# Optimization experiments

Measured on AMD Instinct MI355X. Metric: run time of the kernel, lower is better.

## Reference

```python
"""Hybrid bidirectional RWKV-7 / GLA diffusion backbone: one inference step running DEPTH layers for two request groups that share the same weights.

Each layer: adaLN-modulated RMSNorm -> parallel head groups (RWKV-7 group + GLA group) from ONE combined input projection, concatenated into ONE output projection -> gated residual add -> adaLN-modulated RMSNorm -> squared-ReLU MLP -> gated residual add. One final RMSNorm.

Inputs:
  x_prompt (BATCH, SEQ, D_MODEL)            context tokens of new requests (group i)
  x_sample (DEC_BATCH, DEC_SEQ, D_MODEL)    noisy latent tokens, row-major grid of width GRID_W (group ii)
  c        (DEC_BATCH, D_MODEL)             conditioning vectors of group ii
  state_rwkv_fwd, state_rwkv_bwd (DEC_BATCH, DEPTH, RWKV_HEADS, RWKV_HEAD_DIM, RWKV_HEAD_DIM)  final context RWKV-7 states [value, key]
  state_gla_fwd,  state_gla_bwd  (DEC_BATCH, DEPTH, GLA_HEADS, GLA_KEY_DIM, GLA_VAL_DIM)        final context GLA states [key, value]
  c_ctx (D_MODEL,) learned constant conditioning of context tokens, followed by per-layer weights.
Output tuple:
  (y_prompt (BATCH, SEQ, D_MODEL),
   y_sample (DEC_BATCH, DEC_SEQ, D_MODEL),
   new_state_rwkv_fwd (BATCH, DEPTH, RWKV_HEADS, RWKV_HEAD_DIM, RWKV_HEAD_DIM),
   new_state_rwkv_bwd (BATCH, DEPTH, RWKV_HEADS, RWKV_HEAD_DIM, RWKV_HEAD_DIM),
   new_state_gla_fwd  (BATCH, DEPTH, GLA_HEADS, GLA_KEY_DIM, GLA_VAL_DIM),
   new_state_gla_bwd  (BATCH, DEPTH, GLA_HEADS, GLA_KEY_DIM, GLA_VAL_DIM))
"""
import jax, jax.numpy as jnp
from jax import lax

D_MODEL = 1024
BATCH = 16
SEQ = 256
DEPTH = 1
DEC_BATCH = 4
DEC_SEQ = 2048

GRID_W = 64
RWKV_HEAD_DIM = 64
RWKV_WIDTH = D_MODEL // 2
RWKV_HEADS = RWKV_WIDTH // RWKV_HEAD_DIM
GLA_HEADS = 4
GLA_V_WIDTH = D_MODEL // 2
GLA_VAL_DIM = GLA_V_WIDTH // GLA_HEADS
GLA_QK_WIDTH = GLA_V_WIDTH // 2
GLA_KEY_DIM = GLA_QK_WIDTH // GLA_HEADS
GLA_CHUNK = 32
GLA_GATE_RANK = 16
GLA_GATE_NORMALIZER = 16.0
DECAY_LORA = 64
AAA_LORA = 64
GATE_LORA = 128
D_FF = 4 * D_MODEL
IN_WIDTH = 3 * RWKV_WIDTH + 2 * GLA_QK_WIDTH + 2 * GLA_V_WIDTH
MIX_WIDTH = RWKV_WIDTH + GLA_V_WIDTH
N_MOD = 6
RMS_EPS = 1e-6
LNX_EPS = 64e-5
GLA_NORM_EPS = 1e-5


def _rmsnorm(x, g, eps=RMS_EPS):
    xf = x.astype(jnp.float32)
    y = xf * lax.rsqrt(jnp.mean(xf * xf, axis=-1, keepdims=True) + eps)
    return (y * g.astype(jnp.float32)).astype(x.dtype)


def _shift_seq(x):
    xp = jnp.pad(x, ((0, 0), (1, 1), (0, 0)))
    return 0.5 * (xp[:, :-2] + xp[:, 2:])


def _shift_grid(x):
    b, l, ch = x.shape
    rows = l // GRID_W
    g = jnp.pad(x.reshape(b, rows, GRID_W, ch), ((0, 0), (1, 1), (1, 1), (0, 0)))
    nb = g[:, :-2, 1:-1] + g[:, 2:, 1:-1] + g[:, 1:-1, :-2] + g[:, 1:-1, 2:]
    return (0.25 * nb).reshape(b, l, ch)


def _flip(t):
    return jnp.flip(t, axis=1)


def _rwkv7_scan(r, w, k, v, kk, a, s0):
    def step(s, inp):
        r_t, w_t, k_t, v_t, kk_t, a_t = inp
        sa = jnp.einsum('bhij,bhj->bhi', s, -kk_t)
        s = (s * w_t[:, :, None, :] + sa[..., None] * (kk_t * a_t)[:, :, None, :]
             + v_t[..., None] * k_t[:, :, None, :])
        return s, jnp.einsum('bhij,bhj->bhi', s, r_t)
    xs = tuple(jnp.swapaxes(t, 0, 1) for t in (r, w, k, v, kk, a))
    s_fin, ys = lax.scan(step, s0, xs)
    return jnp.swapaxes(ys, 0, 1), s_fin


def _gla_chunked(q, k, v, log_a, s0):
    b, l, h, _ = q.shape
    n = l // GLA_CHUNK

    def chunks(t):
        return t.reshape(b, n, GLA_CHUNK, h, t.shape[-1]).transpose(0, 1, 3, 2, 4)

    q, k, v, log_a = chunks(q), chunks(k), chunks(v), chunks(log_a)
    cum = jnp.cumsum(log_a, axis=3)
    causal = jnp.tril(jnp.ones((GLA_CHUNK, GLA_CHUNK), dtype=bool))[:, :, None]
    diff = cum[..., :, None, :] - cum[..., None, :, :]
    decay = jnp.where(causal, jnp.exp(jnp.where(causal, diff, 0.0)), 0.0)
    att = jnp.sum(q[..., :, None, :] * k[..., None, :, :] * decay, axis=-1)
    o_intra = jnp.einsum('bnhij,bnhjv->bnhiv', att, v)
    last = cum[..., -1:, :]
    q_in = q * jnp.exp(cum)
    k_in = k * jnp.exp(last - cum)
    g_last = jnp.exp(last[..., 0, :])

    def step(s, inp):
        qc, kc, vc, gc = inp
        o = jnp.einsum('bhck,bhkv->bhcv', qc, s)
        s = gc[..., None] * s + jnp.einsum('bhck,bhcv->bhkv', kc, vc)
        return s, o

    xs = tuple(jnp.moveaxis(t, 1, 0) for t in (q_in, k_in, v, g_last))
    s_fin, o_inter = lax.scan(step, s0, xs)
    o = o_intra + jnp.moveaxis(o_inter, 0, 1)
    return o.transpose(0, 1, 3, 2, 4).reshape(b, l, h, v.shape[-1]), s_fin


def _mixer(h, shift, s_rf, s_rb, s_gf, s_gb, p):
    f32 = jnp.float32
    b, l, _ = h.shape
    R = RWKV_WIDTH
    proj = h @ p['w_in']
    rkv, gq, gkey, gv, gg = jnp.split(
        proj, [3 * R, 3 * R + GLA_QK_WIDTH, 3 * R + 2 * GLA_QK_WIDTH,
               3 * R + 2 * GLA_QK_WIDTH + GLA_V_WIDTH], axis=-1)

    rkv = rkv + p['mu_rkv'] * (shift(rkv) - rkv)
    r, k, v = jnp.split(rkv, 3, axis=-1)
    dh = shift(h) - h
    xw = h + p['mu_wag'][0] * dh
    xa = h + p['mu_wag'][1] * dh
    xg = h + p['mu_wag'][2] * dh

    def heads(t):
        return t.astype(f32).reshape(b, l, RWKV_HEADS, RWKV_HEAD_DIM)

    rh, kh, vh = heads(r), heads(k), heads(v)
    kk = kh * p['k_k'].astype(f32).reshape(RWKV_HEADS, RWKV_HEAD_DIM)
    kk = kk * lax.rsqrt(jnp.maximum(jnp.sum(kk * kk, axis=-1, keepdims=True), 1e-12))
    k_a = p['k_a'].astype(f32).reshape(RWKV_HEADS, RWKV_HEAD_DIM)

    def dir_inputs(d):
        z = (p['w0'][d] + jnp.tanh(xw @ p['w1'][d]) @ p['w2'][d]).astype(f32)
        wh = heads(jnp.exp(-jnp.exp(-jax.nn.softplus(-z) - 0.5)))
        ah = heads(jax.nn.sigmoid(p['a0'][d] + (xa @ p['a1'][d]) @ p['a2'][d]))
        kd = kh * (1.0 + (ah - 1.0) * k_a)
        return wh, ah, kd

    w_f, a_f, kd_f = dir_inputs(0)
    w_b, a_b, kd_b = dir_inputs(1)
    y_f, srf = _rwkv7_scan(rh, w_f, kd_f, vh, kk, a_f, s_rf.astype(f32))
    y_b, srb = _rwkv7_scan(_flip(rh), _flip(w_b), _flip(kd_b), _flip(vh), _flip(kk), _flip(a_b),
                           s_rb.astype(f32))
    y = y_f + _flip(y_b)
    mu = jnp.mean(y, axis=-1, keepdims=True)
    var = jnp.mean(jnp.square(y - mu), axis=-1, keepdims=True)
    yn = ((y - mu) * lax.rsqrt(var + LNX_EPS)).reshape(b, l, R)
    yn = yn * p['lnx_g'].astype(f32) + p['lnx_b'].astype(f32)
    bonus = (jnp.sum(rh * (kd_f + kd_b) * p['r_k'].astype(f32), axis=-1, keepdims=True) * vh).reshape(b, l, R)
    gate = (jax.nn.sigmoid(xg @ p['g1']) @ p['g2']).astype(f32)
    rwkv_out = (yn + bonus) * gate

    def gheads(t, dim):
        return t.astype(f32).reshape(b, l, GLA_HEADS, dim)

    q = gheads(gq, GLA_KEY_DIM) * (GLA_KEY_DIM ** -0.5)
    kg = gheads(gkey, GLA_KEY_DIM)
    vg = gheads(gv, GLA_VAL_DIM)

    def log_gate(d):
        logits = ((h @ p['gk1'][d]) @ p['gk2'][d] + p['gk_b'][d]).astype(f32)
        return gheads(jax.nn.log_sigmoid(logits), GLA_KEY_DIM) / GLA_GATE_NORMALIZER

    o_f, sgf = _gla_chunked(q, kg, vg, log_gate(0), s_gf.astype(f32))
    o_b, sgb = _gla_chunked(_flip(q), _flip(kg), _flip(vg), _flip(log_gate(1)), s_gb.astype(f32))
    o = o_f + _flip(o_b)
    o = (o * lax.rsqrt(jnp.mean(o * o, axis=-1, keepdims=True) + GLA_NORM_EPS)
         * p['gla_norm_g'].astype(f32) * jax.nn.silu(gheads(gg, GLA_VAL_DIM)))
    gla_out = o.reshape(b, l, GLA_V_WIDTH)

    out = jnp.concatenate([rwkv_out, gla_out], axis=-1).astype(h.dtype) @ p['w_out']
    return out, (srf, srb, sgf, sgb)


def _block(x, mod, shift, states, p):
    sh1, sc1, gt1, sh2, sc2, gt2 = jnp.split(mod, N_MOD, axis=-1)
    h = _rmsnorm(x, p['norm1_g']) * (1.0 + sc1) + sh1
    o, new_states = _mixer(h, shift, states[0], states[1], states[2], states[3], p)
    x = x + gt1 * o
    h = _rmsnorm(x, p['norm2_g']) * (1.0 + sc2) + sh2
    f = jnp.square(jax.nn.relu(h @ p['mlp_w1'])) @ p['mlp_w2']
    x = x + gt2 * f
    return x, new_states


def setup_inputs(seed: int = 0) -> dict:
    key = jax.random.key(seed)
    ks = iter(jax.random.split(key, 48))

    def nrm(shape, scale):
        return scale * jax.random.normal(next(ks), shape, jnp.float32)

    def unif(shape, lo, hi):
        return jax.random.uniform(next(ks), shape, jnp.float32, lo, hi)

    D = D_MODEL
    R = RWKV_WIDTH
    L = DEPTH
    return {
        'x_prompt': nrm((BATCH, SEQ, D), 1.0),
        'x_sample': nrm((DEC_BATCH, DEC_SEQ, D), 1.0),
        'c': nrm((DEC_BATCH, D), 1.0),
        'state_rwkv_fwd': nrm((DEC_BATCH, L, RWKV_HEADS, RWKV_HEAD_DIM, RWKV_HEAD_DIM), 0.5),
        'state_rwkv_bwd': nrm((DEC_BATCH, L, RWKV_HEADS, RWKV_HEAD_DIM, RWKV_HEAD_DIM), 0.5),
        'state_gla_fwd': nrm((DEC_BATCH, L, GLA_HEADS, GLA_KEY_DIM, GLA_VAL_DIM), 0.5),
        'state_gla_bwd': nrm((DEC_BATCH, L, GLA_HEADS, GLA_KEY_DIM, GLA_VAL_DIM), 0.5),
        'c_ctx': nrm((D,), 1.0),
        'ada_w': nrm((L, D, N_MOD * D), 0.3 * D ** -0.5),
        'ada_b': nrm((L, N_MOD * D), 0.02),
        'norm1_g': 1.0 + nrm((L, D), 0.01),
        'norm2_g': 1.0 + nrm((L, D), 0.01),
        'w_in': nrm((L, D, IN_WIDTH), D ** -0.5),
        'rwkv_mu_rkv': unif((L, 3 * R), 0.2, 0.8),
        'rwkv_mu_wag': unif((L, 3, D), 0.2, 0.8),
        'rwkv_w0': nrm((L, 2, R), 0.5) - 0.5,
        'rwkv_w1': nrm((L, 2, D, DECAY_LORA), D ** -0.5),
        'rwkv_w2': nrm((L, 2, DECAY_LORA, R), 0.3 * DECAY_LORA ** -0.5),
        'rwkv_a0': nrm((L, 2, R), 0.1),
        'rwkv_a1': nrm((L, 2, D, AAA_LORA), D ** -0.5),
        'rwkv_a2': nrm((L, 2, AAA_LORA, R), 0.3 * AAA_LORA ** -0.5),
        'rwkv_g1': nrm((L, D, GATE_LORA), D ** -0.5),
        'rwkv_g2': nrm((L, GATE_LORA, R), GATE_LORA ** -0.5),
        'rwkv_k_k': 0.85 + nrm((L, R), 0.05),
        'rwkv_k_a': 1.0 + nrm((L, R), 0.05),
        'rwkv_r_k': nrm((L, RWKV_HEADS, RWKV_HEAD_DIM), 0.1),
        'rwkv_lnx_g': 1.0 + nrm((L, R), 0.01),
        'rwkv_lnx_b': nrm((L, R), 0.01),
        'gla_gk1': nrm((L, 2, D, GLA_GATE_RANK), D ** -0.5),
        'gla_gk2': nrm((L, 2, GLA_GATE_RANK, GLA_QK_WIDTH), GLA_GATE_RANK ** -0.5),
        'gla_gk_b': nrm((L, 2, GLA_QK_WIDTH), 0.5) + 1.0,
        'gla_norm_g': 1.0 + nrm((L, GLA_VAL_DIM), 0.01),
        'w_out': nrm((L, MIX_WIDTH, D), MIX_WIDTH ** -0.5),
        'mlp_w1': nrm((L, D, D_FF), D ** -0.5),
        'mlp_w2': nrm((L, D_FF, D), D_FF ** -0.5),
        'final_norm_g': 1.0 + nrm((D,), 0.01),
    }


def reference(x_prompt, x_sample, c, state_rwkv_fwd, state_rwkv_bwd, state_gla_fwd, state_gla_bwd,
              c_ctx, ada_w, ada_b, norm1_g, norm2_g, w_in, rwkv_mu_rkv, rwkv_mu_wag,
              rwkv_w0, rwkv_w1, rwkv_w2, rwkv_a0, rwkv_a1, rwkv_a2, rwkv_g1, rwkv_g2,
              rwkv_k_k, rwkv_k_a, rwkv_r_k, rwkv_lnx_g, rwkv_lnx_b,
              gla_gk1, gla_gk2, gla_gk_b, gla_norm_g, w_out, mlp_w1, mlp_w2, final_norm_g):
    f32 = jnp.float32
    nb = x_prompt.shape[0]
    zr = jnp.zeros((nb, RWKV_HEADS, RWKV_HEAD_DIM, RWKV_HEAD_DIM), f32)
    zg = jnp.zeros((nb, GLA_HEADS, GLA_KEY_DIM, GLA_VAL_DIM), f32)
    ctx_cond = jax.nn.silu(c_ctx)
    lat_cond = jax.nn.silu(c)
    xp, xs = x_prompt, x_sample
    new_rf, new_rb, new_gf, new_gb = [], [], [], []
    for layer in range(DEPTH):
        p = {
            'norm1_g': norm1_g[layer], 'norm2_g': norm2_g[layer], 'w_in': w_in[layer],
            'mu_rkv': rwkv_mu_rkv[layer], 'mu_wag': rwkv_mu_wag[layer],
            'w0': rwkv_w0[layer], 'w1': rwkv_w1[layer], 'w2': rwkv_w2[layer],
            'a0': rwkv_a0[layer], 'a1': rwkv_a1[layer], 'a2': rwkv_a2[layer],
            'g1': rwkv_g1[layer], 'g2': rwkv_g2[layer],
            'k_k': rwkv_k_k[layer], 'k_a': rwkv_k_a[layer], 'r_k': rwkv_r_k[layer],
            'lnx_g': rwkv_lnx_g[layer], 'lnx_b': rwkv_lnx_b[layer],
            'gk1': gla_gk1[layer], 'gk2': gla_gk2[layer], 'gk_b': gla_gk_b[layer],
            'gla_norm_g': gla_norm_g[layer], 'w_out': w_out[layer],
            'mlp_w1': mlp_w1[layer], 'mlp_w2': mlp_w2[layer],
        }
        mod_ctx = (ctx_cond @ ada_w[layer] + ada_b[layer])[None, None, :]
        mod_lat = (lat_cond @ ada_w[layer] + ada_b[layer])[:, None, :]
        xp, (srf, srb, sgf, sgb) = _block(xp, mod_ctx, _shift_seq, (zr, zr, zg, zg), p)
        new_rf.append(srf)
        new_rb.append(srb)
        new_gf.append(sgf)
        new_gb.append(sgb)
        xs, _ = _block(xs, mod_lat, _shift_grid,
                       (state_rwkv_fwd[:, layer], state_rwkv_bwd[:, layer],
                        state_gla_fwd[:, layer], state_gla_bwd[:, layer]), p)
    y_prompt = _rmsnorm(xp, final_norm_g)
    y_sample = _rmsnorm(xs, final_norm_g)
    new_state_rwkv_fwd = jnp.stack(new_rf, axis=1).astype(x_prompt.dtype)
    new_state_rwkv_bwd = jnp.stack(new_rb, axis=1).astype(x_prompt.dtype)
    new_state_gla_fwd = jnp.stack(new_gf, axis=1).astype(x_prompt.dtype)
    new_state_gla_bwd = jnp.stack(new_gb, axis=1).astype(x_prompt.dtype)
    return (y_prompt, y_sample, new_state_rwkv_fwd, new_state_rwkv_bwd, new_state_gla_fwd, new_state_gla_bwd)
```

## Files before the change

kernel.hip:

```cpp
#include <hip/hip_runtime.h>
#include <stdint.h>
#include <cstdio>

typedef unsigned short bf16_t;
typedef short bf16x8 __attribute__((ext_vector_type(8)));
typedef float f32x4 __attribute__((ext_vector_type(4)));

constexpr int D = 1024, NB_P = 16, L_P = 256, NB_S = 4, L_S = 2048;
constexpr int M_P = NB_P * L_P, M_S = NB_S * L_S, M = M_P + M_S;
constexpr int RW = 512, NH = 8, HD = 64, GH = 4, GKD = 64, GVD = 128, GQK = 256;
constexpr int FF = 4096, N1 = 4096, LA = 3072, NMOD = 6 * D;
constexpr int GRID_W = 64, NGRP = M / 16;
constexpr int C_GQ = 1536, C_GK = 1792, C_GV = 2048, C_GG = 2560, C_GATE = 2048;

constexpr size_t MiB = 1u << 20;
constexpr size_t WS_WC1T = 1 * MiB, WS_WOT = 9 * MiB, WS_W1T = 11 * MiB, WS_W2T = 19 * MiB;
constexpr size_t WS_MOD = 27 * MiB;
constexpr size_t WS_XN = 29 * MiB;
constexpr size_t WS_PROJ = 53 * MiB;
constexpr size_t WS_R1 = 149 * MiB;
constexpr size_t WS_RA = 149 * MiB, WS_RR = 173 * MiB, WS_RBK = 197 * MiB, WS_RGC = 245 * MiB, WS_GGC = 248 * MiB, WS_GATT = 249 * MiB + 512 * 1024;
constexpr size_t WS_GQ = 29 * MiB, WS_GKT = 41 * MiB, WS_RV = 11 * MiB;
constexpr size_t DO_BG = 0, DO_RSM = 12 * MiB, DO_GV = 36 * MiB;

__device__ __forceinline__ unsigned f2bf(float f) { unsigned u = __builtin_bit_cast(unsigned, f); return (u + 0x7fffu + ((u >> 16) & 1u)) >> 16; }
__device__ __forceinline__ float bf2f(bf16_t h) { return __builtin_bit_cast(float, (unsigned)h << 16); }
__device__ __forceinline__ float sigmoidf_(float x) { return 1.f / (1.f + __expf(-x)); }
__device__ __forceinline__ float log_sigmoidf_(float x) { return fminf(x, 0.f) - log1pf(__expf(-fabsf(x))); }

struct Tok { int b, t, L, base, modi; bool sample; };
__device__ __forceinline__ Tok tok_of(int m) {
    Tok k;
    if (m < M_P) { k.b = m / L_P; k.t = m % L_P; k.L = L_P; k.base = k.b * L_P; k.modi = 0; k.sample = false; }
    else { int q = m - M_P; k.b = q / L_S; k.t = q % L_S; k.L = L_S; k.base = M_P + k.b * L_S; k.modi = 1 + k.b; k.sample = true; }
    return k;
}
struct Nb { int n0, n1, n2, n3; float wgt; };
__device__ __forceinline__ Nb shift_nb(const Tok& k) {
    Nb r; r.n0 = r.n1 = r.n2 = r.n3 = -1;
    if (!k.sample) { r.wgt = 0.5f; if (k.t > 0) r.n0 = k.base + k.t - 1; if (k.t < k.L - 1) r.n1 = k.base + k.t + 1; }
    else { r.wgt = 0.25f; const int row = k.t / GRID_W, col = k.t % GRID_W;
        if (row > 0) r.n0 = k.base + k.t - GRID_W; if (row < L_S / GRID_W - 1) r.n1 = k.base + k.t + GRID_W;
        if (col > 0) r.n2 = k.base + k.t - 1; if (col < GRID_W - 1) r.n3 = k.base + k.t + 1; }
    return r;
}

#define LAS __attribute__((address_space(3)))
namespace pg8 {
#define PG8_LAS __attribute__((address_space(3)))
typedef unsigned short bf16_t;
typedef short bf16x8 __attribute__((ext_vector_type(8)));
typedef float f32x4 __attribute__((ext_vector_type(4)));
typedef unsigned u32x4 __attribute__((ext_vector_type(4)));
constexpr int BM = 256, BK = 64, HALF = 128, HTB = HALF * BK * 2  , STAGE_BYTES = 8 * HTB, NXCD = 8, WGM = 8;

__host__ __device__ __forceinline__ int lds_byte(int r, int c) { const int st = (r >> 4) * 2 + (c >> 5), rr = r & 15, cc = c & 31, ob = rr * 64 + cc * 2; return st * 1024 + (ob ^ (((ob >> 9) & 1) << 5)); }
__host__ __device__ __forceinline__ void stage_rc(int b, int& R, int& C) { const int st = b / 1024, sb = b % 1024, swz = sb ^ (((sb >> 9) & 1) << 5); R = (st >> 1) * 16 + swz / 64; C = (st & 1) * 32 + (swz % 64) / 2; }
__host__ __device__ __forceinline__ int perm32(int rho) { const int n = rho >> 4, i = rho & 15; return 8 * (i >> 2) + 4 * n + (i & 3); }

struct Unit { int pm, pn; };
struct Gemm { const bf16_t* A; const bf16_t* Bt; int M, N, K; };

struct StaticOrder {
    int nM, nN, nwg, G, c;
    __host__ __device__ void init(int M, int N, int G_, int c_) { nM = M / BM; nN = N / BM; nwg = nM * nN; G = G_; c = c_; }
    __host__ __device__ bool next(int i, Unit& u) const {
        const long L = (long)i * G + c; if (L >= nwg) return false;
        int wgid = (int)L; { const int q = nwg / NXCD, r = nwg % NXCD, xcd = wgid % NXCD, off = wgid / NXCD; wgid = (xcd < r ? xcd * (q + 1) : r * (q + 1) + (xcd - r) * q) + off; }
        const int nig = WGM * nN, gid = wgid / nig, fm = gid * WGM, gsz = (nM - fm) < WGM ? (nM - fm) : WGM;
        u.pm = fm + ((wgid % nig) % gsz); u.pn = (wgid % nig) / gsz; return true;
    }
    __device__ __forceinline__ void a_ready(const Unit&) const {}
    __device__ __forceinline__ void done(const Unit&) const {}
};

typedef float cvt_f32x2 __attribute__((ext_vector_type(2))); typedef __bf16 cvt_bf16x2 __attribute__((ext_vector_type(2)));
__device__ __forceinline__ unsigned cvt_pk_bf16(float lo, float hi) { const cvt_f32x2 v = {lo, hi}; const cvt_bf16x2 b = __builtin_convertvector(v, cvt_bf16x2); return __builtin_bit_cast(unsigned, b); }
typedef float f32x2 __attribute__((ext_vector_type(2)));
template <int ACT  > struct EpiBf16 {
    static constexpr bool PERM = true, AFTER_DRAIN = false;
    bf16_t* O; int ldc;
    __device__ __forceinline__ void operator()(const f32x4 (&acc)[2][2][4][2], const Unit& u, int wr, int wc, int fr, int fq) const {
        const int row0 = u.pm * BM + wr * 64 + fr; const int col0 = u.pn * BM + wc * 32 + 8 * fq;
#pragma unroll
        for (int ai = 0; ai < 2; ++ai)
#pragma unroll
            for (int m = 0; m < 4; ++m) { bf16_t* rowp = O + (size_t)(row0 + ai * HALF + m * 16) * ldc + col0;
#pragma unroll
                for (int bj = 0; bj < 2; ++bj) { f32x4 v0 = acc[ai][bj][m][0], v1 = acc[ai][bj][m][1];
                    if (ACT == 2) {
#pragma unroll
                        for (int q = 0; q < 4; ++q) { const float a = fmaxf(v0[q], 0.f), b = fmaxf(v1[q], 0.f); v0[q] = a * a; v1[q] = b * b; } }
                    u32x4 w; w.x = cvt_pk_bf16(v0[0], v0[1]); w.y = cvt_pk_bf16(v0[2], v0[3]); w.z = cvt_pk_bf16(v1[0], v1[1]); w.w = cvt_pk_bf16(v1[2], v1[3]);
                    *(u32x4*)(rowp + bj * HALF) = w; } }
    }
};
struct EpiGateRes {
    static constexpr bool PERM = false, AFTER_DRAIN = false;
    const float* xa; const float* xb; int split; float* out; const float* mod; int gate_off;
    __device__ __forceinline__ void operator()(const f32x4 (&acc)[2][2][4][2], const Unit& u, int wr, int wc, int fr, int fq) const {
        const int row0 = u.pm * BM + wr * 64 + fr, col0 = u.pn * BM + wc * 32 + 4 * fq;
        const int modi = u.pm < 16 ? 0 : 1 + ((u.pm - 16) >> 3);
        const float* g = mod + (size_t)modi * 6144 + gate_off + col0;
        f32x4 gv[2][2];
#pragma unroll
        for (int bj = 0; bj < 2; ++bj)
#pragma unroll
            for (int n = 0; n < 2; ++n) gv[bj][n] = *(const f32x4*)(g + bj * HALF + n * 16);
#pragma unroll
        for (int ai = 0; ai < 2; ++ai)
#pragma unroll
            for (int m = 0; m < 4; ++m) { const int row = row0 + ai * HALF + m * 16;
                const float* bp = (row < split ? xa + (size_t)row * 1024 : xb + (size_t)(row - split) * 1024) + col0; float* op = out + (size_t)row * 1024 + col0;
#pragma unroll
                for (int bj = 0; bj < 2; ++bj)
#pragma unroll
                    for (int n = 0; n < 2; ++n) { const f32x4 bs = *(const f32x4*)(bp + bj * HALF + n * 16); *(f32x4*)(op + bj * HALF + n * 16) = bs + gv[bj][n] * acc[ai][bj][m][n]; } }
    }
};
template <class Epi, class Sched, bool ALIGN_EPI = false, bool SP2 = false>
__device__ __forceinline__ void gemm_phase(PG8_LAS unsigned char* lds, const Gemm g, const Sched& S, const Epi& E) {
    const int tid = threadIdx.x, wid = __builtin_amdgcn_readfirstlane(tid >> 6), lane = tid & 63, wr = wid >> 2, wc = wid & 3, fr = lane & 15, fq = lane >> 4;
    const int K = g.K, nt = K / BK;
    unsigned voffA[2], voffB[2];
#pragma unroll
    for (int i = 0; i < 2; ++i) { int R, C; stage_rc(tid * 16 + i * 8192, R, C); const int Rb = Epi::PERM ? ((R & ~31) + perm32(R & 31)) : R;
        voffA[i] = (unsigned)(R * K + C) * 2u; voffB[i] = (unsigned)(Rb * K + C) * 2u; }
    const size_t kstep = (size_t)(BK * 2);
    const size_t hstep = (size_t)HALF * K * 2;
    const size_t tstep = 2 * hstep;
    const unsigned ldsw = (unsigned)wid * 1024u;
    const int aoff = lds_byte(wr * 64 + fr, fq * 8), boff = lds_byte(wc * 32 + fr, fq * 8);
#define PG8_SA(b, h) (((b) * 2 + (h)) * HTB)
#define PG8_SB(b, h) ((4 + (b) * 2 + (h)) * HTB)
#define PG8_STAGE(bufoff, gbase, voff) do { _Pragma("unroll") for (int _i = 0; _i < 2; ++_i) \
        __builtin_amdgcn_global_load_lds((const unsigned*)((const char*)(gbase) + (voff)[_i]), (PG8_LAS unsigned*)(lds + (bufoff) + ldsw + _i * 8192), 16, 0, 0); } while (0)
#define PG8_LDA(dst, b, h) do { _Pragma("unroll") for (int m = 0; m < 4; ++m) _Pragma("unroll") for (int k = 0; k < 2; ++k) dst[m][k] = *(const PG8_LAS bf16x8*)(lds + PG8_SA(b, h) + aoff + m * 2048 + k * 1024); } while (0)
#define PG8_LDB(dst, b, h) do { _Pragma("unroll") for (int n = 0; n < 2; ++n) _Pragma("unroll") for (int k = 0; k < 2; ++k) dst[n][k] = *(const PG8_LAS bf16x8*)(lds + PG8_SB(b, h) + boff + n * 2048 + k * 1024); } while (0)
#define PG8_MMA(ai, bj, At, Bt) do { __builtin_amdgcn_s_setprio(1); _Pragma("unroll") for (int m = 0; m < 4; ++m) _Pragma("unroll") for (int n = 0; n < 2; ++n) _Pragma("unroll") for (int k = 0; k < 2; ++k) \
        acc[ai][bj][m][n] = __builtin_amdgcn_mfma_f32_16x16x32_bf16(Bt[n][k], At[m][k], acc[ai][bj][m][n], 0, 0, 0); __builtin_amdgcn_s_setprio(0); } while (0)
#define PG8_WAIT_V(n) asm volatile("s_waitcnt vmcnt(" #n ")" ::: "memory")
#define PG8_WAIT_L(n) asm volatile("s_waitcnt lgkmcnt(" #n ")" ::: "memory")
#define PG8_BAR __builtin_amdgcn_s_barrier()
#define PG8_SCHED __builtin_amdgcn_sched_barrier(0)
    Unit cur, nxt; int ui = 0;
    if (!S.next(0, cur)) return;
    f32x4 acc[2][2][4][2];
#pragma unroll
    for (int a = 0; a < 2; ++a)
#pragma unroll
        for (int b = 0; b < 2; ++b)
#pragma unroll
            for (int m = 0; m < 4; ++m)
#pragma unroll
                for (int n = 0; n < 2; ++n) acc[a][b][m][n] = (f32x4){0.f, 0.f, 0.f, 0.f};
    bf16x8 At[4][2], B0[2][2], B1[2][2];
    const char* cA = (const char*)g.A + (size_t)cur.pm * tstep; const char* cB = (const char*)g.Bt + (size_t)cur.pn * tstep;
    S.a_ready(cur);
    if constexpr (SP2) {
        PG8_STAGE(PG8_SB(0, 0), cB, voffB); PG8_STAGE(PG8_SB(0, 1), cB + hstep, voffB); PG8_STAGE(PG8_SA(0, 0), cA, voffA); PG8_STAGE(PG8_SA(0, 1), cA + hstep, voffA);
        if (wr == 1) PG8_BAR;
        PG8_WAIT_V(2); PG8_BAR;
        PG8_STAGE(PG8_SB(1, 0), cB + kstep, voffB); PG8_STAGE(PG8_SA(1, 0), cA + kstep, voffA); PG8_STAGE(PG8_SB(1, 1), cB + hstep + kstep, voffB);
        PG8_WAIT_V(6); PG8_BAR;
    } else {
        PG8_STAGE(PG8_SB(0, 0), cB, voffB); PG8_STAGE(PG8_SA(0, 0), cA, voffA); PG8_STAGE(PG8_SB(0, 1), cB + hstep, voffB); PG8_STAGE(PG8_SA(0, 1), cA + hstep, voffA);
        if (wr == 1) PG8_BAR;
        PG8_WAIT_V(4); PG8_BAR;
        PG8_STAGE(PG8_SB(1, 0), cB + kstep, voffB); PG8_STAGE(PG8_SA(1, 0), cA + kstep, voffA); PG8_STAGE(PG8_SB(1, 1), cB + hstep + kstep, voffB);
        PG8_WAIT_V(6); PG8_BAR;
    }
    for (;;) {
        const bool has_next = S.next(ui + 1, nxt);
        const char* nA = has_next ? (const char*)g.A + (size_t)nxt.pm * tstep : cA; const char* nB = has_next ? (const char*)g.Bt + (size_t)nxt.pn * tstep : cB;
        for (int t = 0; t < nt; t += 2) {
            const bool last = (t == nt - 2);
            const char* a1 = cA + (size_t)(t + 1) * kstep;
            const char* a2 = last ? nA : cA + (size_t)(t + 2) * kstep; const char* b2 = last ? nB : cB + (size_t)(t + 2) * kstep;
            const char* a3 = a2 + kstep; const char* b3 = b2 + kstep;
            if (last && has_next) S.a_ready(nxt);
            if constexpr (SP2) {
            PG8_LDB(B0, 0, 0); PG8_LDB(B1, 0, 1); PG8_SCHED; PG8_LDA(At, 0, 0); PG8_STAGE(PG8_SA(1, 1), a1 + hstep, voffA);
            PG8_WAIT_V(8); PG8_WAIT_L(0); PG8_BAR; PG8_MMA(0, 0, At, B0); PG8_MMA(0, 1, At, B1); PG8_BAR; PG8_SCHED;
            PG8_LDA(At, 0, 1); PG8_STAGE(PG8_SB(0, 0), b2, voffB); PG8_STAGE(PG8_SB(0, 1), b2 + hstep, voffB); PG8_STAGE(PG8_SA(0, 0), a2, voffA);
            PG8_WAIT_V(8); PG8_WAIT_L(0); PG8_BAR; PG8_MMA(1, 0, At, B0); PG8_MMA(1, 1, At, B1); PG8_BAR; PG8_SCHED;
            PG8_LDB(B0, 1, 0); PG8_LDB(B1, 1, 1); PG8_SCHED; PG8_LDA(At, 1, 0); PG8_STAGE(PG8_SA(0, 1), a2 + hstep, voffA);
            PG8_WAIT_V(8); PG8_WAIT_L(0); PG8_BAR; PG8_MMA(0, 0, At, B0); PG8_MMA(0, 1, At, B1); PG8_BAR; PG8_SCHED;
            PG8_LDA(At, 1, 1); PG8_STAGE(PG8_SB(1, 0), b3, voffB); PG8_STAGE(PG8_SB(1, 1), b3 + hstep, voffB); PG8_STAGE(PG8_SA(1, 0), a3, voffA);
            PG8_WAIT_V(8); PG8_WAIT_L(0); PG8_BAR; PG8_MMA(1, 0, At, B0); PG8_MMA(1, 1, At, B1); PG8_BAR; PG8_SCHED;
            } else {
            PG8_LDB(B0, 0, 0); PG8_SCHED; PG8_LDA(At, 0, 0); PG8_STAGE(PG8_SA(1, 1), a1 + hstep, voffA);
            PG8_WAIT_L(8); PG8_BAR; PG8_WAIT_L(0); PG8_MMA(0, 0, At, B0); PG8_BAR; PG8_SCHED;
            PG8_LDB(B1, 0, 1); PG8_STAGE(PG8_SB(0, 0), b2, voffB);
            PG8_BAR; PG8_WAIT_L(0); PG8_MMA(0, 1, At, B1); PG8_BAR;
            PG8_LDA(At, 0, 1); PG8_STAGE(PG8_SA(0, 0), a2, voffA);
            PG8_BAR; PG8_WAIT_L(0); PG8_MMA(1, 0, At, B0); PG8_BAR; PG8_SCHED;
            PG8_STAGE(PG8_SB(0, 1), b2 + hstep, voffB);
            PG8_WAIT_V(6); PG8_BAR; PG8_MMA(1, 1, At, B1); PG8_BAR;
            PG8_LDB(B0, 1, 0); PG8_SCHED; PG8_LDA(At, 1, 0); PG8_STAGE(PG8_SA(0, 1), a2 + hstep, voffA);
            PG8_WAIT_L(8); PG8_BAR; PG8_WAIT_L(0); PG8_MMA(0, 0, At, B0); PG8_BAR; PG8_SCHED;
            PG8_LDB(B1, 1, 1); PG8_STAGE(PG8_SB(1, 0), b3, voffB);
            PG8_BAR; PG8_WAIT_L(0); PG8_MMA(0, 1, At, B1); PG8_BAR;
            PG8_LDA(At, 1, 1); PG8_STAGE(PG8_SA(1, 0), a3, voffA);
            PG8_BAR; PG8_WAIT_L(0); PG8_MMA(1, 0, At, B0); PG8_BAR; PG8_SCHED;
            PG8_STAGE(PG8_SB(1, 1), b3 + hstep, voffB);
            PG8_WAIT_V(6); PG8_BAR; PG8_MMA(1, 1, At, B1); PG8_BAR;
            }
        }
        if constexpr (ALIGN_EPI) { if (wr == 0) PG8_BAR; }
        if constexpr (!Epi::AFTER_DRAIN) { E(acc, cur, wr, wc, fr, fq); S.done(cur); }
        if (!has_next) break;
#pragma unroll
        for (int a = 0; a < 2; ++a)
#pragma unroll
            for (int b = 0; b < 2; ++b)
#pragma unroll
                for (int m = 0; m < 4; ++m)
#pragma unroll
                    for (int n = 0; n < 2; ++n) acc[a][b][m][n] = (f32x4){0.f, 0.f, 0.f, 0.f};
        cur = nxt; cA = nA; cB = nB; ++ui;
        if constexpr (ALIGN_EPI) { if (wr == 1) PG8_BAR; }
    }
    PG8_WAIT_V(0);
    if constexpr (!ALIGN_EPI) { if (wr == 0) PG8_BAR; }
    PG8_BAR;
    if constexpr (Epi::AFTER_DRAIN) { E.fused(acc, cur, wr, wc, fr, fq, lds, wid, lane); S.done(cur); }
#undef PG8_SA
#undef PG8_SB
#undef PG8_STAGE
#undef PG8_LDA
#undef PG8_LDB
#undef PG8_MMA
#undef PG8_WAIT_V
#undef PG8_WAIT_L
#undef PG8_BAR
#undef PG8_SCHED
}
}
#define XB_TMO      128
#define XB_XCNT(j)  (256  + 64 * (j))
#define XB_XSUB(j)  (1280 + 64 * (j))
#define XB_XGEN(j)  (2304 + 64 * (j))
#define XB_TOP      3328
#define XB_TOPGEN   3392
#define XCD_BAR_WORDS 3456
#define XB_SPIN_CAP (1u << 18)

__device__ __forceinline__ unsigned xb_ld(unsigned* p)              { return __hip_atomic_load(p, __ATOMIC_RELAXED, __HIP_MEMORY_SCOPE_AGENT); }
__device__ __forceinline__ unsigned xb_add(unsigned* p, unsigned v) { return __hip_atomic_fetch_add(p, v, __ATOMIC_RELAXED, __HIP_MEMORY_SCOPE_AGENT); }
__device__ __forceinline__ unsigned xb_xcc_id() { return (unsigned)__builtin_amdgcn_s_getreg((3 << 11) | 20) & 0xFu; }
#define XB_SPIN(cond, bar) do { unsigned _sp = 0; while (cond) { __builtin_amdgcn_s_sleep(1); \
    if ((++_sp & 255u) == 0u) { if (xb_ld(&(bar)[XB_TMO])) break; if (_sp > XB_SPIN_CAP) { atomicAdd(&(bar)[XB_TMO], 1u); break; } } } } while (0)

struct XcdBarrier {
    unsigned* bar; unsigned x;
    volatile LAS unsigned* st;
};

__device__ __forceinline__ XcdBarrier xcd_barrier_post(unsigned* bar, volatile LAS unsigned* st) {
    XcdBarrier b; b.bar = bar; b.x = xb_xcc_id(); b.st = st;
    if (threadIdx.x == 0) (void)xb_add(&bar[XB_XCNT(b.x)], 1u);
    return b;
}
__device__ __forceinline__ void xcd_barrier_complete(unsigned* bar, unsigned x, unsigned& nloc, unsigned& nx) {
    const unsigned G = gridDim.x * gridDim.y * gridDim.z;
    unsigned sum, cnt, mine, sp = 0u;
    for (;;) {
        sum = 0u; cnt = 0u; mine = 0u;
#pragma unroll
        for (unsigned j = 0; j < 16; ++j) { const unsigned c = xb_ld(&bar[XB_XCNT(j)]); sum += c; cnt += (c > 0u) ? 1u : 0u; mine = (j == x) ? c : mine; }
        if (sum == G) break;
        __builtin_amdgcn_s_sleep(1);
        if ((++sp & 255u) == 0u) { if (xb_ld(&bar[XB_TMO])) break; if (sp > XB_SPIN_CAP) { atomicAdd(&bar[XB_TMO], 1u); break; } }
    }
    nloc = mine > 0u ? mine : 1u; nx = cnt > 0u ? cnt : 1u;
}

__device__ __forceinline__ void xcd_barrier(const XcdBarrier& b) {
    asm volatile("s_waitcnt vmcnt(0)" ::: "memory");
    __syncthreads();
    if (threadIdx.x == 0) {
        unsigned* bar = b.bar;
        __builtin_amdgcn_s_waitcnt(0);
        unsigned nloc = b.st[0], nx = b.st[1];
        if (nloc == 0u) { xcd_barrier_complete(bar, b.x, nloc, nx); b.st[0] = nloc; b.st[1] = nx; }
        const unsigned old = xb_add(&bar[XB_XSUB(b.x)], 1u);
        const unsigned gen = old / nloc;
        if (old + 1u == (gen + 1u) * nloc) {
            __builtin_amdgcn_fence(__ATOMIC_RELEASE, "agent");
            asm volatile("s_waitcnt vmcnt(0)" ::: "memory");
            const unsigned og = xb_add(&bar[XB_TOP], 1u);
            const unsigned tg = og / nx;
            if (og + 1u == (tg + 1u) * nx) xb_add(&bar[XB_TOPGEN], 1u);
            else XB_SPIN(xb_ld(&bar[XB_TOPGEN]) == tg, bar);
            __builtin_amdgcn_fence(__ATOMIC_ACQUIRE, "agent");
            xb_add(&bar[XB_XGEN(b.x)], 1u);
            asm volatile("s_waitcnt vmcnt(0)" ::: "memory");
        } else {
            XB_SPIN(xb_ld(&bar[XB_XGEN(b.x)]) == gen, bar);
            __builtin_amdgcn_fence(__ATOMIC_ACQUIRE, "agent");
            asm volatile("s_waitcnt vmcnt(0)" ::: "memory");
        }
    }
    __syncthreads();
}

constexpr int NWAVES = 8;
constexpr int RING_BYTES = 131072, LDSCTL_OFF = RING_BYTES, MISC_OFF = LDSCTL_OFF + 320, LDS_BYTES = 147456;
constexpr size_t CTL_ZERO_BYTES = 1 * MiB;
constexpr int CW_BAR = 4096;
constexpr size_t WS_MODP = WS_MOD + 256 * 1024;
constexpr size_t WS_LW2T = 28 * MiB, WS_LA2T = WS_LW2T + 128 * 1024, WS_LG2T = WS_LW2T + 256 * 1024, WS_LGK2T = WS_LW2T + 384 * 1024;
#define LDS_WAIT() asm volatile("s_waitcnt lgkmcnt(0)" ::: "memory")
#define VM_WAIT() asm volatile("s_waitcnt vmcnt(0)" ::: "memory")
typedef unsigned v4u __attribute__((ext_vector_type(4)));
typedef unsigned u32x4_t __attribute__((ext_vector_type(4)));
__device__ __forceinline__ unsigned pk2(float lo, float hi) { return f2bf(lo) | (f2bf(hi) << 16); }
__device__ __forceinline__ float wave_sum(float v) {
#pragma unroll
    for (int o = 1; o < 64; o <<= 1) v += __shfl_xor(v, o);
    return v;
}

struct SrcPlain { const float* W; int N; __device__ __forceinline__ float operator()(int k, int n) const { return W[(size_t)k * N + n]; } };
struct SrcFold { const float *mu_wag, *w1, *a1, *g1, *gk1;
    __device__ __forceinline__ float operator()(int k, int j) const {
        float v = 0.f;
        if (j < 768) { const int part = j >> 7, c = j & 127, which = part % 3; const bool bpart = part >= 3;
            const float mu = mu_wag[which * D + k], f = bpart ? mu : 1.f - mu; float w;
            if (which == 0) w = w1[((size_t)(c >> 6) * D + k) * 64 + (c & 63)];
            else if (which == 1) w = a1[((size_t)(c >> 6) * D + k) * 64 + (c & 63)];
            else w = g1[(size_t)k * 128 + c];
            v = f * w;
        } else if (j < 800) { const int c = j - 768; v = gk1[((size_t)(c >> 4) * D + k) * 16 + (c & 15)]; }
        return v; } };
template <class Src> __device__ __forceinline__ void p0_transpose_item(const Src& src, int K, int nblk, bf16_t* WT, int row_off, LAS float* scr, int item, int lane) {
    const int kb = item / nblk, nb = item % nblk, k0 = 64 * kb, n0 = 32 * nb;
#pragma unroll 8
    for (int i = 0; i < 32; ++i) { const int kk = 2 * i + (lane >> 5); scr[kk * 33 + (lane & 31)] = src(k0 + kk, n0 + (lane & 31)); }
    LDS_WAIT(); asm volatile("" ::: "memory");
    const int c = lane & 7;
#pragma unroll
    for (int j = 0; j < 4; ++j) { const int n = (lane >> 3) + 8 * j; const LAS float* s = scr + (8 * c) * 33 + n;
        v4u o; o.x = pk2(s[0 * 33], s[1 * 33]); o.y = pk2(s[2 * 33], s[3 * 33]); o.z = pk2(s[4 * 33], s[5 * 33]); o.w = pk2(s[6 * 33], s[7 * 33]);
        *(v4u*)(WT + (size_t)(row_off + n0 + n) * K + k0 + 8 * c) = o; }
    LDS_WAIT(); asm volatile("" ::: "memory");
}
__device__ __forceinline__ void p0_mod_task(const float* c, const float* c_ctx, const float* ada_w, float* MODP, LAS float* scr, int task, int lane) {
    const int cg = task >> 2, ks = task & 3, col = cg * 64 + lane, k0 = ks * 256;
    for (int e = lane; e < 5 * 256; e += 64) { const int b = e >> 8, kk = e & 255; const float x = (b == 0 ? c_ctx : c + (size_t)(b - 1) * D)[k0 + kk]; scr[kk * 8 + b] = x * sigmoidf_(x); }
    LDS_WAIT(); asm volatile("" ::: "memory");
    float a0 = 0.f, a1 = 0.f, a2 = 0.f, a3 = 0.f, a4 = 0.f;
    const float* wp = ada_w + (size_t)k0 * NMOD + col;
#pragma unroll 8
    for (int kk = 0; kk < 256; ++kk) { const float w = wp[(size_t)kk * NMOD]; const f32x4 t = *(const LAS f32x4*)(scr + kk * 8); const float t4 = scr[kk * 8 + 4];
        a0 += t.x * w; a1 += t.y * w; a2 += t.z * w; a3 += t.w * w; a4 += t4 * w; }
    float* o = MODP + (size_t)(ks * 5) * NMOD + col;
    o[0] = a0; o[NMOD] = a1; o[2 * NMOD] = a2; o[3 * NMOD] = a3; o[4 * NMOD] = a4;
    LDS_WAIT(); asm volatile("" ::: "memory");
}
__device__ __forceinline__ void norm_row_bf16(const float* xrow, bf16_t* orow, const LAS float* tg, const LAS float* ts, int lane) {
    const f32x4* xr = (const f32x4*)xrow + lane;
    f32x4 v[4]; float s = 0.f;
#pragma unroll
    for (int j = 0; j < 4; ++j) { v[j] = xr[64 * j]; s += (v[j].x * v[j].x + v[j].y * v[j].y) + (v[j].z * v[j].z + v[j].w * v[j].w); }
    const float rs = rsqrtf(wave_sum(s) * (1.f / D) + 1e-6f);
    unsigned long long* o8 = (unsigned long long*)orow + lane;
#pragma unroll
    for (int j = 0; j < 4; ++j) { const f32x4 g = *(const LAS f32x4*)(tg + 4 * lane + 256 * j), sh = *(const LAS f32x4*)(ts + 4 * lane + 256 * j);
        const f32x4 y = v[j] * rs * g + sh; o8[64 * j] = (unsigned long long)pk2(y.x, y.y) | ((unsigned long long)pk2(y.z, y.w) << 32); }
}


typedef unsigned u32x2 __attribute__((ext_vector_type(2)));
typedef float f32x2_t __attribute__((ext_vector_type(2))); typedef __bf16 bf16x2_t __attribute__((ext_vector_type(2)));
__device__ __forceinline__ unsigned cvtpk(float lo, float hi) { const f32x2_t v = {lo, hi}; const bf16x2_t b = __builtin_convertvector(v, bf16x2_t); return __builtin_bit_cast(unsigned, b); }
__device__ __forceinline__ u32x2 tr_read4(LAS const unsigned char* p) {
    typedef short v4i16_t __attribute__((ext_vector_type(4)));
    return __builtin_bit_cast(u32x2, __builtin_amdgcn_ds_read_tr16_b64_v4i16((LAS v4i16_t*)p));
}
__device__ __forceinline__ bf16x8 frag_lo(u32x2 lo) { const u32x4_t v = {lo.x, lo.y, 0u, 0u}; return __builtin_bit_cast(bf16x8, v); }
__device__ __forceinline__ bf16x8 frag_2(u32x2 lo, u32x2 hi) { const u32x4_t v = {lo.x, lo.y, hi.x, hi.y}; return __builtin_bit_cast(bf16x8, v); }
__device__ __forceinline__ f32x4 bf4_to_f32(u32x2 v) { f32x4 o; o[0] = __builtin_bit_cast(float, v.x << 16); o[1] = __builtin_bit_cast(float, v.x & 0xffff0000u); o[2] = __builtin_bit_cast(float, v.y << 16); o[3] = __builtin_bit_cast(float, v.y & 0xffff0000u); return o; }
__device__ __forceinline__ u32x2 f32_to_bf4(f32x4 v) { u32x2 o; o.x = cvtpk(v[0], v[1]); o.y = cvtpk(v[2], v[3]); return o; }
__device__ __forceinline__ float fast_tanh(float x) { return 1.f - 2.f / (__expf(2.f * x) + 1.f); }
#define MFMA16(a, b, c) __builtin_amdgcn_mfma_f32_16x16x32_bf16((a), (b), (c), 0, 0, 0)
__device__ __forceinline__ float row_prefix(float x, int n) {
#pragma unroll
    for (int dl = 1; dl < 16; dl <<= 1) { const float t = __shfl_up(x, dl, 16); if (n >= dl) x += t; }
    return x;
}
__device__ __forceinline__ float row_last(float x, int lane) { return __shfl(x, lane | 15); }
__device__ __forceinline__ f32x4 row_mirror4(f32x4 v) { f32x4 o; o[0] = __shfl_xor(v[0], 15); o[1] = __shfl_xor(v[1], 15); o[2] = __shfl_xor(v[2], 15); o[3] = __shfl_xor(v[3], 15); return o; }
__device__ __forceinline__ f32x4 exp4(f32x4 v) { f32x4 o; o[0] = __expf(v[0]); o[1] = __expf(v[1]); o[2] = __expf(v[2]); o[3] = __expf(v[3]); return o; }

constexpr int LORA_RS = 848;
constexpr int TS = 144;
struct NbPtr { const bf16_t *p0, *p1, *p2, *p3; float w0, w1, w2, w3; };
__device__ __forceinline__ NbPtr nb_ptrs(const bf16_t* proj, int m) {
    const Tok k = tok_of(m); const Nb nb = shift_nb(k); NbPtr r; const bf16_t* own = proj + (size_t)m * N1;
    r.p0 = nb.n0 >= 0 ? proj + (size_t)nb.n0 * N1 : own; r.w0 = nb.n0 >= 0 ? nb.wgt : 0.f;
    r.p1 = nb.n1 >= 0 ? proj + (size_t)nb.n1 * N1 : own; r.w1 = nb.n1 >= 0 ? nb.wgt : 0.f;
    r.p2 = nb.n2 >= 0 ? proj + (size_t)nb.n2 * N1 : own; r.w2 = nb.n2 >= 0 ? nb.wgt : 0.f;
    r.p3 = nb.n3 >= 0 ? proj + (size_t)nb.n3 * N1 : own; r.w3 = nb.n3 >= 0 ? nb.wgt : 0.f;
    return r;
}
__device__ __forceinline__ void stageA_lora(int g, const bf16_t* proj, LAS unsigned char* lora, int tid) {
    const int tau = tid >> 5, c5 = tid & 31, m = g * 16 + tau; const bool sample = m >= M_P;
    const NbPtr P = nb_ptrs(proj, m);
    const bf16_t* row = proj + (size_t)m * N1 + LA + c5;
    const bf16_t *q0 = P.p0 + LA + 384 + c5, *q1 = P.p1 + LA + 384 + c5, *q2 = P.p2 + LA + 384 + c5, *q3 = P.p3 + LA + 384 + c5;
    LAS bf16_t* out = (LAS bf16_t*)(lora + tau * LORA_RS) + c5;
#pragma unroll
    for (int i = 0; i < 12; ++i) {
        float s = P.w0 * bf2f(q0[32 * i]) + P.w1 * bf2f(q1[32 * i]);
        if (sample) s += P.w2 * bf2f(q2[32 * i]) + P.w3 * bf2f(q3[32 * i]);
        float v = bf2f(row[32 * i]) + s;
        if (i < 4) v = fast_tanh(v); else if (i >= 8) v = sigmoidf_(v);
        out[32 * i] = (bf16_t)f2bf(v); }
    out[384] = row[768];
}
struct StageAW { const float *mu_rkv, *w0, *a0, *k_k, *k_a, *r_k, *gk_b; const bf16_t *w2t, *a2t, *g2t, *gk2t; };

__device__ __forceinline__ f32x4 mm16(f32x4 xt, f32x4 y, f32x4 c) { return MFMA16(frag_lo(f32_to_bf4(xt)), frag_lo(f32_to_bf4(y)), c); }

__device__ __forceinline__ void stageA_unit(int g, int wave, bf16_t* proj, const StageAW& W, LAS const unsigned char* lora, LAS unsigned char* scr, unsigned char* ws, unsigned char* dout, int lane) {
    const int n = lane & 15, q = lane >> 4, m = g * 16 + n, h = wave; const bool sample = m >= M_P;
    const int qq = (lane >> 2) & 3, p4 = lane & 3;
    const f32x4 zero4 = {0.f, 0.f, 0.f, 0.f};
    LAS unsigned char* TB0 = scr; LAS unsigned char* TB1 = scr + 2304; LAS unsigned char* TV = scr + 4608;
    f32x4 rr[4], kx[4], vv[4], kk[4];
    {   const NbPtr P = nb_ptrs(proj, m);
        const int cb = h * 64 + 4 * q;
        const bf16_t* own = proj + (size_t)m * N1 + cb; const bf16_t *q0 = P.p0 + cb, *q1 = P.p1 + cb, *q2 = P.p2 + cb, *q3 = P.p3 + cb;
        const float* mup = W.mu_rkv + cb; const float* kkp = W.k_k + cb;
        float ss = 0.f;
#pragma unroll
        for (int nt = 0; nt < 4; ++nt) {
#pragma unroll
            for (int qn = 0; qn < 3; ++qn) { const int off = qn * RW + 16 * nt;
                const f32x4 x = bf4_to_f32(*(const u32x2*)(own + off));
                f32x4 s = bf4_to_f32(*(const u32x2*)(q0 + off)) * P.w0 + bf4_to_f32(*(const u32x2*)(q1 + off)) * P.w1;
                if (sample) s += bf4_to_f32(*(const u32x2*)(q2 + off)) * P.w2 + bf4_to_f32(*(const u32x2*)(q3 + off)) * P.w3;
                const f32x4 mu = *(const f32x4*)(mup + off); const f32x4 o = x + mu * (s - x);
                if (qn == 0) rr[nt] = o; else if (qn == 1) kx[nt] = o; else vv[nt] = o; }
            kk[nt] = kx[nt] * *(const f32x4*)(kkp + 16 * nt);
            ss += (kk[nt][0] * kk[nt][0] + kk[nt][1] * kk[nt][1]) + (kk[nt][2] * kk[nt][2] + kk[nt][3] * kk[nt][3]);
            asm volatile("" ::: "memory");
        }
        ss += __shfl_xor(ss, 16); ss += __shfl_xor(ss, 32);
        const float rn = rsqrtf(fmaxf(ss, 1e-12f));
#pragma unroll
        for (int nt = 0; nt < 4; ++nt) { kk[nt] = kk[nt] * rn; *(LAS u32x2*)(TV + n * TS + (16 * nt + 4 * q) * 2) = f32_to_bf4(vv[nt]); }
    }
    const size_t uh = (size_t)g * NH + h;
    LDS_WAIT(); asm volatile("" ::: "memory");
#pragma unroll
    for (int vs = 0; vs < 4; ++vs) *(u32x2*)(ws + WS_RV + ((uh * 4 + vs) * 64 + lane) * 8) = tr_read4(TV + (4 * q + qq) * TS + (16 * vs + 4 * p4) * 2);
    float rk_tok = 0.f;
#pragma unroll 1
    for (int d = 0; d < 2; ++d) {
        const size_t ud = uh * 2 + d; const int nd = d ? 15 - n : n;
        if (d) {
#pragma unroll
            for (int nt = 0; nt < 4; ++nt) { rr[nt] = row_mirror4(rr[nt]); kx[nt] = row_mirror4(kx[nt]); kk[nt] = row_mirror4(kk[nt]); } }
        f32x4 lw[4], bb[4], kd[4]; float rks = 0.f;
#pragma unroll
        for (int nt = 0; nt < 4; ++nt) {
            const int chn = h * 64 + 16 * nt;
            f32x4 zw = *(const f32x4*)(W.w0 + d * RW + chn + 4 * q), za = *(const f32x4*)(W.a0 + d * RW + chn + 4 * q);
#pragma unroll
            for (int ks = 0; ks < 2; ++ks) {
                const bf16x8 bw = *(const LAS bf16x8*)(lora + nd * LORA_RS + (d * 64 + 32 * ks + 8 * q) * 2), ba = *(const LAS bf16x8*)(lora + nd * LORA_RS + (128 + d * 64 + 32 * ks + 8 * q) * 2);
                const bf16x8 aw = *(const bf16x8*)(W.w2t + ((size_t)d * RW + chn + n) * 64 + 32 * ks + 8 * q), aa = *(const bf16x8*)(W.a2t + ((size_t)d * RW + chn + n) * 64 + 32 * ks + 8 * q);
                zw = MFMA16(aw, bw, zw); za = MFMA16(aa, ba, za);
            }
            const f32x4 ka4 = *(const f32x4*)(W.k_a + chn + 4 * q), rk4 = *(const f32x4*)(W.r_k + chn + 4 * q);
#pragma unroll
            for (int r = 0; r < 4; ++r) { lw[nt][r] = -0.6065306597126334f * sigmoidf_(zw[r]); const float av = sigmoidf_(za[r]);
                bb[nt][r] = kk[nt][r] * av; kd[nt][r] = kx[nt][r] * (1.f + (av - 1.f) * ka4[r]); rks += rr[nt][r] * kd[nt][r] * rk4[r]; }
            asm volatile("" ::: "memory");
        }
        rks += __shfl_xor(rks, 16); rks += __shfl_xor(rks, 32);
        rk_tok += d ? __shfl_xor(rks, 15) : rks;
        u32x2 pa[4], pr[4], pb[4], pk[4];
#pragma unroll
        for (int nt = 0; nt < 4; ++nt) {
            f32x4 cum, cumC;
#pragma unroll
            for (int r = 0; r < 4; ++r) { cum[r] = row_prefix(lw[nt][r], n); cumC[r] = row_last(cum[r], lane); }
            const f32x4 ex = exp4(cum - lw[nt]), e1 = exp4(cum), ei = exp4(-cum), ec = exp4(cumC - cum);
            pa[nt] = f32_to_bf4(-(kk[nt] * ex)); pr[nt] = f32_to_bf4(rr[nt] * e1); pb[nt] = f32_to_bf4(bb[nt] * ei); pk[nt] = f32_to_bf4(kd[nt] * ei);
            *(LAS u32x2*)(TB0 + n * TS + (16 * nt + 4 * q) * 2) = f32_to_bf4(bb[nt] * ec); *(LAS u32x2*)(TB1 + n * TS + (16 * nt + 4 * q) * 2) = f32_to_bf4(kd[nt] * ec);
            if (n == 0) *(f32x4*)(ws + WS_RGC + (ud * 64 + 16 * nt + 4 * q) * 4) = exp4(cumC);
        }
        bf16x8 fa[2], fr[2], fb[2], fk[2];
#pragma unroll
        for (int ks = 0; ks < 2; ++ks) { fa[ks] = frag_2(pa[2 * ks], pa[2 * ks + 1]); fr[ks] = frag_2(pr[2 * ks], pr[2 * ks + 1]); fb[ks] = frag_2(pb[2 * ks], pb[2 * ks + 1]); fk[ks] = frag_2(pk[2 * ks], pk[2 * ks + 1]);
            *(bf16x8*)(ws + WS_RA + ((ud * 2 + ks) * 64 + lane) * 16) = fa[ks]; *(bf16x8*)(ws + WS_RR + ((ud * 2 + ks) * 64 + lane) * 16) = fr[ks]; }
        f32x4 L = zero4, LT = zero4, LakT = zero4, MrbT = zero4, MrkT = zero4;
#pragma unroll
        for (int ks = 0; ks < 2; ++ks) { L = MFMA16(fa[ks], fb[ks], L); LT = MFMA16(fb[ks], fa[ks], LT); LakT = MFMA16(fk[ks], fa[ks], LakT); MrbT = MFMA16(fb[ks], fr[ks], MrbT); MrkT = MFMA16(fk[ks], fr[ks], MrkT); }
        f32x4 I4;
#pragma unroll
        for (int r = 0; r < 4; ++r) { const int row = 4 * q + r;
            L[r] = n < row ? L[r] : 0.f;
            LT[r] = row < n ? LT[r] : 0.f; LakT[r] = row < n ? LakT[r] : 0.f;
            MrbT[r] = row <= n ? MrbT[r] : 0.f; MrkT[r] = row <= n ? MrkT[r] : 0.f;
            I4[r] = row == n ? 1.f : 0.f; }
        const f32x4 P2 = mm16(LT, L, zero4), P2T = mm16(L, LT, zero4);
        const f32x4 P4 = mm16(P2T, P2, zero4), P4T = mm16(P2, P2T, zero4);
        const f32x4 P8T = mm16(P4, P4T, zero4);
        const f32x4 T1 = I4 + L, T1T = I4 + LT;
        const f32x4 T2 = mm16(P2T, T1, T1), T2T = mm16(T1, P2T, T1T);
        const f32x4 T4 = mm16(P4T, T2, T2), T4T = mm16(T2, P4T, T2T);
        const f32x4 T8T = mm16(T4, P8T, T4T);
        *(bf16x8*)(dout + DO_RSM + ((ud * 2 + 0) * 64 + lane) * 16) = frag_2(f32_to_bf4(MrbT), f32_to_bf4(MrkT));
        *(bf16x8*)(dout + DO_RSM + ((ud * 2 + 1) * 64 + lane) * 16) = frag_2(f32_to_bf4(T8T), f32_to_bf4(LakT));
        LDS_WAIT(); asm volatile("" ::: "memory");
#pragma unroll
        for (int kt = 0; kt < 4; ++kt) { const u32x2 tb = tr_read4(TB0 + (4 * q + qq) * TS + (16 * kt + 4 * p4) * 2), tk = tr_read4(TB1 + (4 * q + qq) * TS + (16 * kt + 4 * p4) * 2);
            *(bf16x8*)(ws + WS_RBK + ((ud * 4 + kt) * 64 + lane) * 16) = frag_2(tb, tk); }
        LDS_WAIT(); asm volatile("" ::: "memory");
    }
    u32x2 gpk[4], bgpk[4];
#pragma unroll
    for (int nt = 0; nt < 4; ++nt) { const int chn = h * 64 + 16 * nt; f32x4 gz = zero4;
#pragma unroll
        for (int ks = 0; ks < 4; ++ks) { const bf16x8 b = *(const LAS bf16x8*)(lora + n * LORA_RS + (256 + 32 * ks + 8 * q) * 2), a = *(const bf16x8*)(W.g2t + ((size_t)chn + n) * 128 + 32 * ks + 8 * q);
            gz = MFMA16(a, b, gz); }
        gpk[nt] = f32_to_bf4(gz); bgpk[nt] = f32_to_bf4(vv[nt] * gz * rk_tok); asm volatile("" ::: "memory"); }
    {   const int hg = wave >> 1, d = wave & 1, nd = d ? 15 - n : n; const size_t md = (size_t)g * 16 + nd;
        const size_t ud = ((size_t)g * GH + hg) * 2 + d, uhg = (size_t)g * GH + hg;
        LAS unsigned char* KT = scr; LAS unsigned char* VT = scr + 2304;
        f32x4 lg[4];
#pragma unroll
        for (int nt = 0; nt < 4; ++nt) { const int cn = hg * 64 + 16 * nt; f32x4 z = *(const f32x4*)(W.gk_b + d * GQK + cn + 4 * q);
            bf16x8 b = *(const LAS bf16x8*)(lora + nd * LORA_RS + (384 + d * 16 + 8 * (q & 1)) * 2); if (q >= 2) b = (bf16x8){0, 0, 0, 0, 0, 0, 0, 0};
            const bf16x8 a = *(const bf16x8*)(W.gk2t + ((size_t)d * GQK + cn + n) * 32 + 8 * q);
            z = MFMA16(a, b, z);
#pragma unroll
            for (int r = 0; r < 4; ++r) lg[nt][r] = log_sigmoidf_(z[r]) * (1.f / 16.f); }
        u32x2 pq[4], pkh[4];
#pragma unroll
        for (int nt = 0; nt < 4; ++nt) {
            const f32x4 qv = bf4_to_f32(*(const u32x2*)(proj + md * N1 + C_GQ + hg * 64 + 16 * nt + 4 * q)), kv = bf4_to_f32(*(const u32x2*)(proj + md * N1 + C_GK + hg * 64 + 16 * nt + 4 * q));
            f32x4 cum, cumC;
#pragma unroll
            for (int r = 0; r < 4; ++r) { cum[r] = row_prefix(lg[nt][r], n); cumC[r] = row_last(cum[r], lane); }
            const f32x4 e1 = exp4(cum), ei = exp4(-cum), ec = exp4(cumC - cum);
            pq[nt] = f32_to_bf4(qv * e1 * 0.125f); pkh[nt] = f32_to_bf4(kv * ei);
            *(LAS u32x2*)(KT + n * TS + (16 * nt + 4 * q) * 2) = f32_to_bf4(kv * ec);
            if (n == 0) *(f32x4*)(ws + WS_GGC + (ud * 64 + 16 * nt + 4 * q) * 4) = exp4(cumC);
        }
        if (d == 0) {
#pragma unroll
            for (int i = 0; i < 4; ++i) { const int row = 4 * i + q; const u32x4_t v = *(const u32x4_t*)(proj + (size_t)(g * 16 + row) * N1 + C_GV + hg * 128 + n * 8);
                *(LAS u32x4_t*)(VT + row * 272 + n * 16) = v; }
        }
        f32x4 at = zero4;
#pragma unroll
        for (int ks = 0; ks < 2; ++ks) { const bf16x8 fq = frag_2(pq[2 * ks], pq[2 * ks + 1]), fkh = frag_2(pkh[2 * ks], pkh[2 * ks + 1]);
            *(bf16x8*)(ws + WS_GQ + ((ud * 2 + ks) * 64 + lane) * 16) = fq;
            at = MFMA16(fkh, fq, at); }
#pragma unroll
        for (int r = 0; r < 4; ++r) at[r] = (4 * q + r <= n) ? at[r] : 0.f;
        *(u32x2*)(ws + WS_GATT + (ud * 64 + lane) * 8) = f32_to_bf4(at);
        LDS_WAIT(); asm volatile("" ::: "memory");
#pragma unroll
        for (int kt = 0; kt < 4; ++kt) *(u32x2*)(ws + WS_GKT + ((ud * 4 + kt) * 64 + lane) * 8) = tr_read4(KT + (4 * q + qq) * TS + (16 * kt + 4 * p4) * 2);
        if (d == 0) {
#pragma unroll
            for (int vs = 0; vs < 8; ++vs) *(u32x2*)(dout + DO_GV + ((uhg * 8 + vs) * 64 + lane) * 8) = tr_read4(VT + (4 * q + qq) * 272 + (16 * vs + 4 * p4) * 2);
        }
        LDS_WAIT(); asm volatile("" ::: "memory");
    }
    __syncthreads();
#pragma unroll
    for (int nt = 0; nt < 4; ++nt) { const int chn = h * 64 + 16 * nt + 4 * q;
        *(u32x2*)(proj + (size_t)m * N1 + C_GATE + chn) = gpk[nt]; *(u32x2*)(dout + DO_BG + ((size_t)m * RW + chn) * 2) = bgpk[nt]; }
}

__device__ __forceinline__ void gla_scan_unit(int unit, const unsigned char* ws, const unsigned char* dout, bf16_t* proj, const float* s_f, const float* s_b, float* os_f, float* os_b, int vs, int lane) {
    const int d = unit & 1, hg = (unit >> 1) & 3, bb = unit >> 3;
    const bool sample = bb >= NB_P; const int b = sample ? bb - NB_P : bb, NC = (sample ? L_S : L_P) / 16, g0 = (sample ? M_P + b * L_S : b * L_P) / 16;
    const int n = lane & 15, q = lane >> 4;
    f32x4 acc[4];
    if (sample) { const float* s0 = (d ? s_b : s_f) + (size_t)(b * GH + hg) * 64 * 128 + 16 * vs + n;
#pragma unroll
        for (int kt = 0; kt < 4; ++kt)
#pragma unroll
            for (int r = 0; r < 4; ++r) acc[kt][r] = s0[(size_t)(16 * kt + 4 * q + r) * 128]; }
    else {
#pragma unroll
        for (int kt = 0; kt < 4; ++kt) acc[kt] = (f32x4){0.f, 0.f, 0.f, 0.f}; }
    const int vlane = d ? (3 - q) * 16 + n : lane;
    for (int c = 0; c < NC; ++c) {
        const int g = g0 + (d ? NC - 1 - c : c);
        const size_t ud = (size_t)(g * 4 + hg) * 2 + d, uh = (size_t)g * 4 + hg;
        const bf16x8 q0 = *(const bf16x8*)(ws + WS_GQ + ((ud * 2 + 0) * 64 + lane) * 16), q1 = *(const bf16x8*)(ws + WS_GQ + ((ud * 2 + 1) * 64 + lane) * 16);
        const u32x2 att = *(const u32x2*)(ws + WS_GATT + (ud * 64 + lane) * 8);
        u32x2 kt4[4];
#pragma unroll
        for (int kt = 0; kt < 4; ++kt) kt4[kt] = *(const u32x2*)(ws + WS_GKT + ((ud * 4 + kt) * 64 + lane) * 8);
        u32x2 vv = *(const u32x2*)(dout + DO_GV + ((uh * 8 + vs) * 64 + vlane) * 8);
        if (d) { const unsigned a = vv.x, bq = vv.y; vv.x = (bq >> 16) | (bq << 16); vv.y = (a >> 16) | (a << 16); }
        f32x4 gc[4];
#pragma unroll
        for (int kt = 0; kt < 4; ++kt) gc[kt] = *(const f32x4*)(ws + WS_GGC + (ud * 64 + 16 * kt + 4 * q) * 4);
        u32x4_t sb0, sb1;
        sb0.x = cvtpk(acc[0][0], acc[0][1]); sb0.y = cvtpk(acc[0][2], acc[0][3]); sb0.z = cvtpk(acc[1][0], acc[1][1]); sb0.w = cvtpk(acc[1][2], acc[1][3]);
        sb1.x = cvtpk(acc[2][0], acc[2][1]); sb1.y = cvtpk(acc[2][2], acc[2][3]); sb1.z = cvtpk(acc[3][0], acc[3][1]); sb1.w = cvtpk(acc[3][2], acc[3][3]);
        const bf16x8 vb = frag_lo(vv);
        f32x4 o = {0.f, 0.f, 0.f, 0.f};
        o = __builtin_amdgcn_mfma_f32_16x16x32_bf16(q0, __builtin_bit_cast(bf16x8, sb0), o, 0, 0, 0);
        o = __builtin_amdgcn_mfma_f32_16x16x32_bf16(q1, __builtin_bit_cast(bf16x8, sb1), o, 0, 0, 0);
        o = __builtin_amdgcn_mfma_f32_16x16x32_bf16(frag_lo(att), vb, o, 0, 0, 0);
#pragma unroll
        for (int kt = 0; kt < 4; ++kt) { acc[kt] = acc[kt] * gc[kt]; acc[kt] = __builtin_amdgcn_mfma_f32_16x16x32_bf16(frag_lo(kt4[kt]), vb, acc[kt], 0, 0, 0); }
#pragma unroll
        for (int r = 0; r < 4; ++r) { const int tau = 4 * q + r; const size_t m = (size_t)g * 16 + (d ? 15 - tau : tau);
            proj[m * N1 + 1024 + d * 512 + hg * 128 + 16 * vs + n] = (bf16_t)f2bf(o[r]); }
    }
    if (!sample) { float* os = (d ? os_b : os_f) + (size_t)(b * GH + hg) * 64 * 128 + 16 * vs + n;
#pragma unroll
        for (int kt = 0; kt < 4; ++kt)
#pragma unroll
            for (int r = 0; r < 4; ++r) os[(size_t)(16 * kt + 4 * q + r) * 128] = acc[kt][r]; }
}


struct RFrag { bf16x8 ra0, ra1, rr0, rr1, sm0; u32x4_t sm1; bf16x8 bk0, bk1, bk2, bk3; u32x2 vv; f32x4 gc0, gc1, gc2, gc3; };
__device__ __forceinline__ RFrag rwkv_load(const unsigned char* ws, const unsigned char* dout, size_t ud, size_t uh, int vs, int lane, int vlane, int q) {
    RFrag f;
    f.ra0 = *(const bf16x8*)(ws + WS_RA + ((ud * 2 + 0) * 64 + lane) * 16); f.ra1 = *(const bf16x8*)(ws + WS_RA + ((ud * 2 + 1) * 64 + lane) * 16);
    f.rr0 = *(const bf16x8*)(ws + WS_RR + ((ud * 2 + 0) * 64 + lane) * 16); f.rr1 = *(const bf16x8*)(ws + WS_RR + ((ud * 2 + 1) * 64 + lane) * 16);
    f.sm0 = *(const bf16x8*)(dout + DO_RSM + ((ud * 2 + 0) * 64 + lane) * 16); f.sm1 = *(const u32x4_t*)(dout + DO_RSM + ((ud * 2 + 1) * 64 + lane) * 16);
    f.bk0 = *(const bf16x8*)(ws + WS_RBK + ((ud * 4 + 0) * 64 + lane) * 16); f.bk1 = *(const bf16x8*)(ws + WS_RBK + ((ud * 4 + 1) * 64 + lane) * 16);
    f.bk2 = *(const bf16x8*)(ws + WS_RBK + ((ud * 4 + 2) * 64 + lane) * 16); f.bk3 = *(const bf16x8*)(ws + WS_RBK + ((ud * 4 + 3) * 64 + lane) * 16);
    f.vv = *(const u32x2*)(ws + WS_RV + ((uh * 4 + vs) * 64 + vlane) * 8);
    f.gc0 = *(const f32x4*)(ws + WS_RGC + (ud * 64 + 0 + 4 * q) * 4); f.gc1 = *(const f32x4*)(ws + WS_RGC + (ud * 64 + 16 + 4 * q) * 4);
    f.gc2 = *(const f32x4*)(ws + WS_RGC + (ud * 64 + 32 + 4 * q) * 4); f.gc3 = *(const f32x4*)(ws + WS_RGC + (ud * 64 + 48 + 4 * q) * 4);
    return f;
}
__device__ __forceinline__ void rwkv_scan_unit(int unit, const unsigned char* ws, const unsigned char* dout, bf16_t* proj, const float* s_f, const float* s_b, float* os_f, float* os_b, int vs, int lane) {
    const int d = unit & 1, h = (unit >> 1) & 7, bb = unit >> 4;
    const bool sample = bb >= NB_P; const int b = sample ? bb - NB_P : bb, NC = (sample ? L_S : L_P) / 16, g0 = (sample ? M_P + b * L_S : b * L_P) / 16;
    const int n = lane & 15, q = lane >> 4; const int vlane = d ? (3 - q) * 16 + n : lane;
    const f32x4 zero4 = {0.f, 0.f, 0.f, 0.f};
    f32x4 acc[4];
    if (sample) { const float* s0 = (d ? s_b : s_f) + ((size_t)(b * NH + h) * 64 + 16 * vs + n) * 64 + 4 * q;
#pragma unroll
        for (int kt = 0; kt < 4; ++kt) acc[kt] = *(const f32x4*)(s0 + 16 * kt); }
    else {
#pragma unroll
        for (int kt = 0; kt < 4; ++kt) acc[kt] = zero4; }
    RFrag cur = rwkv_load(ws, dout, ((size_t)(g0 + (d ? NC - 1 : 0)) * NH + h) * 2 + d, (size_t)(g0 + (d ? NC - 1 : 0)) * NH + h, vs, lane, vlane, q);
    for (int c = 0; c < NC; ++c) {
        const int g = g0 + (d ? NC - 1 - c : c);
        const int c2 = c + 1 < NC ? c + 1 : c; const int g2 = g0 + (d ? NC - 1 - c2 : c2);
        const RFrag nxt = rwkv_load(ws, dout, ((size_t)g2 * NH + h) * 2 + d, (size_t)g2 * NH + h, vs, lane, vlane, q);
        u32x2 vv = cur.vv; if (d) { const unsigned a0 = vv.x, a1 = vv.y; vv.x = (a1 >> 16) | (a1 << 16); vv.y = (a0 >> 16) | (a0 << 16); }
        u32x4_t sb0, sb1;
        sb0.x = cvtpk(acc[0][0], acc[0][1]); sb0.y = cvtpk(acc[0][2], acc[0][3]); sb0.z = cvtpk(acc[1][0], acc[1][1]); sb0.w = cvtpk(acc[1][2], acc[1][3]);
        sb1.x = cvtpk(acc[2][0], acc[2][1]); sb1.y = cvtpk(acc[2][2], acc[2][3]); sb1.z = cvtpk(acc[3][0], acc[3][1]); sb1.w = cvtpk(acc[3][2], acc[3][3]);
        const bf16x8 s0f = __builtin_bit_cast(bf16x8, sb0), s1f = __builtin_bit_cast(bf16x8, sb1), vlo = frag_lo(vv);
        const u32x2 tlo = {cur.sm1.x, cur.sm1.y}, lak = {cur.sm1.z, cur.sm1.w};
        f32x4 x = MFMA16(cur.ra0, s0f, zero4); x = MFMA16(cur.ra1, s1f, x); x = MFMA16(frag_lo(lak), vlo, x);
        const f32x4 sa = MFMA16(frag_lo(tlo), frag_lo(f32_to_bf4(x)), zero4);
        const bf16x8 sv = frag_2(f32_to_bf4(sa), vv);
        f32x4 y = MFMA16(cur.rr0, s0f, zero4); y = MFMA16(cur.rr1, s1f, y); y = MFMA16(cur.sm0, sv, y);
        acc[0] = MFMA16(cur.bk0, sv, acc[0] * cur.gc0); acc[1] = MFMA16(cur.bk1, sv, acc[1] * cur.gc1);
        acc[2] = MFMA16(cur.bk2, sv, acc[2] * cur.gc2); acc[3] = MFMA16(cur.bk3, sv, acc[3] * cur.gc3);
#pragma unroll
        for (int r = 0; r < 4; ++r) { const int tau = 4 * q + r; const size_t mm = (size_t)g * 16 + (d ? 15 - tau : tau);
            proj[mm * N1 + d * RW + h * 64 + 16 * vs + n] = (bf16_t)f2bf(y[r]); }
        cur = nxt;
    }
    if (!sample) { float* os = (d ? os_b : os_f) + ((size_t)(b * NH + h) * 64 + 16 * vs + n) * 64 + 4 * q;
#pragma unroll
        for (int kt = 0; kt < 4; ++kt) *(f32x4*)(os + 16 * kt) = acc[kt]; }
}

enum { PH_P0 = 0, PH_NORM1, PH_GEMM1, PH_PREP, PH_SCAN, PH_COMB, PH_GOUT, PH_NORM2, PH_MLP1, PH_MLP2, PH_FINAL, PH_END };
struct Args { const float* in[36]; float* out; unsigned char* ws; int ph_lo, ph_hi, li, pad; };

__global__ void __launch_bounds__(NWAVES * 64, 2) mega_fwd(Args args) {
    extern __shared__ __attribute__((aligned(16))) unsigned char lds_raw[];
    LAS unsigned char* lds = (LAS unsigned char*)lds_raw;
    volatile LAS unsigned* MISC = (volatile LAS unsigned*)(lds + MISC_OFF);
    const int tid = threadIdx.x, lane = tid & 63, wave = __builtin_amdgcn_readfirstlane(tid >> 6);
    const int G = gridDim.x, bx = blockIdx.x; const int vcu = (G % 8 == 0) ? (bx % 8) * (G / 8) + bx / 8 : bx;
    const int gw = vcu * NWAVES + wave, NGW = G * NWAVES;
    unsigned char* ws = args.ws; float* outf = args.out; unsigned char* dout = (unsigned char*)args.out;
    for (int u = tid; u < (LDS_BYTES - LDSCTL_OFF) / 4; u += NWAVES * 64) ((LAS unsigned*)(lds + LDSCTL_OFF))[u] = 0u;
    __syncthreads();
    XcdBarrier bar = xcd_barrier_post((unsigned*)ws + CW_BAR + args.li * XCD_BAR_WORDS, MISC + 8);
    const int lo = args.ph_lo, hi = args.ph_hi;
#define IN(k) (lo <= (k) && (k) < hi)
#define SEAM(k) do { if (IN(k) && IN((k) + 1)) xcd_barrier(bar); } while (0)

    const float* x_prompt = args.in[0]; const float* x_sample = args.in[1];
    bf16_t* WC1T = (bf16_t*)(ws + WS_WC1T); bf16_t* WOT = (bf16_t*)(ws + WS_WOT); bf16_t* W1T = (bf16_t*)(ws + WS_W1T); bf16_t* W2T = (bf16_t*)(ws + WS_W2T);
    float* MOD = (float*)(ws + WS_MOD); float* MODP = (float*)(ws + WS_MODP);
    bf16_t* XN = (bf16_t*)(ws + WS_XN); bf16_t* MIX = XN; bf16_t* PROJ = (bf16_t*)(ws + WS_PROJ); bf16_t* HB = PROJ; bf16_t* XN2 = (bf16_t*)(ws + WS_R1);
    float* OS_RF = outf + (size_t)M * D; float* OS_RB = OS_RF + 524288; float* OS_GF = OS_RB + 524288; float* OS_GB = OS_GF + 524288;

    if (IN(PH_P0)) {
        LAS float* scr = (LAS float*)(lds + wave * 16384);
        constexpr int I_MOD = 96 * 4, I_IN = 16 * 96, I_FOLD = 16 * 32, I_O = 16 * 32, I_S = 16 * 4 + 32 + 1;
        constexpr int NITEMS = I_MOD + I_IN + I_FOLD + I_O + I_S;
        const SrcPlain s_in{args.in[12], 3072}, s_o{args.in[32], D};
        const SrcFold s_f{args.in[14], args.in[16], args.in[19], args.in[21], args.in[28]};
        for (int it = gw; it < NITEMS; it += NGW) {
            int r = it;
            if (r < I_MOD) { p0_mod_task(args.in[2], args.in[7], args.in[8], MODP, scr, r, lane); continue; } r -= I_MOD;
            if (r < I_IN) { p0_transpose_item(s_in, D, 96, WC1T, 0, scr, r, lane); continue; } r -= I_IN;
            if (r < I_FOLD) { p0_transpose_item(s_f, D, 32, WC1T, LA, scr, r, lane); continue; } r -= I_FOLD;
            if (r < I_O) { p0_transpose_item(s_o, D, 32, WOT, 0, scr, r, lane); continue; } r -= I_O;
            if (r < 64) { const int which = r >> 5, dd = (r >> 4) & 1; const SrcPlain s{args.in[which ? 20 : 17] + (size_t)dd * 64 * RW, RW};
                p0_transpose_item(s, 64, 16, (bf16_t*)(ws + (which ? WS_LA2T : WS_LW2T)) + (size_t)dd * RW * 64, 0, scr, r & 15, lane); continue; } r -= 64;
            if (r < 32) { const SrcPlain s{args.in[22], RW}; p0_transpose_item(s, 128, 16, (bf16_t*)(ws + WS_LG2T), 0, scr, r, lane); continue; }
            { const float* gk2 = args.in[29]; bf16_t* o = (bf16_t*)(ws + WS_LGK2T);
              for (int e = lane; e < 2 * 256 * 32; e += 64) { const int dd = e >> 13, c = (e >> 5) & 255, rk = e & 31; o[e] = rk < 16 ? (bf16_t)f2bf(gk2[((size_t)dd * 16 + rk) * GQK + c]) : (bf16_t)0; } }
        }
    }
    SEAM(PH_P0);
    if (IN(PH_NORM1)) {
        const float* ada_b = args.in[9]; const float* g1n = args.in[10];
        LAS float* TG = (LAS float*)lds; LAS float* TS_ = TG + 5 * 1024;
        for (int e = tid; e < 5 * 1024; e += NWAVES * 64) { const int b = e >> 10, c = e & 1023; float sh = ada_b[c], sc = ada_b[D + c];
#pragma unroll
            for (int ks = 0; ks < 4; ++ks) { sh += MODP[(size_t)(ks * 5 + b) * NMOD + c]; sc += MODP[(size_t)(ks * 5 + b) * NMOD + D + c]; }
            TG[e] = g1n[c] * (1.f + sc); TS_[e] = sh; }
        for (int e = bx * (NWAVES * 64) + tid; e < 5 * NMOD; e += G * NWAVES * 64) { const int b = e / NMOD, c = e % NMOD; float v = ada_b[c];
#pragma unroll
            for (int ks = 0; ks < 4; ++ks) v += MODP[(size_t)(ks * 5 + b) * NMOD + c];
            MOD[e] = v; }
        __syncthreads();
        for (int m = gw; m < M; m += NGW) { const int modi = m < M_P ? 0 : 1 + ((m - M_P) >> 11);
            norm_row_bf16(m < M_P ? x_prompt + (size_t)m * D : x_sample + (size_t)(m - M_P) * D, XN + (size_t)m * D, TG + modi * 1024, TS_ + modi * 1024, lane); }
        __syncthreads();
    }
    SEAM(PH_NORM1);
    if (IN(PH_GEMM1)) {
        pg8::Gemm g{XN, WC1T, M, N1, D}; pg8::StaticOrder S; S.init(M, N1, G, bx);
        pg8::EpiBf16<0> E{PROJ, N1};
        pg8::gemm_phase<pg8::EpiBf16<0>, pg8::StaticOrder, true, true>(lds, g, S, E);
    }
    SEAM(PH_GEMM1);
    if (IN(PH_PREP)) {
        const StageAW W{args.in[13], args.in[15], args.in[18], args.in[23], args.in[24], args.in[25], args.in[30],
                        (const bf16_t*)(ws + WS_LW2T), (const bf16_t*)(ws + WS_LA2T), (const bf16_t*)(ws + WS_LG2T), (const bf16_t*)(ws + WS_LGK2T)};
        for (int g = vcu; g < NGRP; g += G) {
            __syncthreads();
            stageA_lora(g, PROJ, lds, tid);
            __syncthreads();
            stageA_unit(g, wave, PROJ, W, lds, lds + 16384 + wave * 8192, ws, dout, lane);
        }
    }
    SEAM(PH_PREP);
    if (IN(PH_SCAN)) {
        const float *srf = args.in[3], *srb = args.in[4], *sgf = args.in[5], *sgb = args.in[6];
        if (bx < 64) { if (wave < 4) rwkv_scan_unit(256 + bx, ws, dout, PROJ, srf, srb, OS_RF, OS_RB, wave, lane); }
        else if (bx < 96) gla_scan_unit(128 + (bx - 64), ws, dout, PROJ, sgf, sgb, OS_GF, OS_GB, wave, lane);
        else { const int nw = G - 96;
            for (int s = bx - 96; s < 256; s += nw) {
                if (s < 128) rwkv_scan_unit(2 * s + (wave >> 2), ws, dout, PROJ, srf, srb, OS_RF, OS_RB, wave & 3, lane);
                else gla_scan_unit(s - 128, ws, dout, PROJ, sgf, sgb, OS_GF, OS_GB, wave, lane); } }
    }
    SEAM(PH_SCAN);
    if (IN(PH_COMB)) {
        const float* lnx_g = args.in[26]; const float* lnx_b = args.in[27]; const float* gla_g = args.in[31];
        const f32x4 lg0 = *(const f32x4*)(lnx_g + lane * 8), lg1 = *(const f32x4*)(lnx_g + lane * 8 + 4), lb0 = *(const f32x4*)(lnx_b + lane * 8), lb1 = *(const f32x4*)(lnx_b + lane * 8 + 4);
        const f32x4 gn0 = *(const f32x4*)(gla_g + ((lane * 8) & 127)), gn1 = *(const f32x4*)(gla_g + ((lane * 8) & 127) + 4);
        for (int m = gw; m < M; m += NGW) {
            const bf16_t* row = PROJ + (size_t)m * N1;
            const u32x4_t yf = *(const u32x4_t*)(row + lane * 8), yb = *(const u32x4_t*)(row + RW + lane * 8), of = *(const u32x4_t*)(row + 1024 + lane * 8), ob = *(const u32x4_t*)(row + 1536 + lane * 8);
            const u32x4_t gt = *(const u32x4_t*)(row + C_GATE + lane * 8), gg = *(const u32x4_t*)(row + C_GG + lane * 8), bg = *(const u32x4_t*)(dout + DO_BG + ((size_t)m * RW + lane * 8) * 2);
            f32x4 y0 = bf4_to_f32((u32x2){yf.x, yf.y}) + bf4_to_f32((u32x2){yb.x, yb.y}), y1 = bf4_to_f32((u32x2){yf.z, yf.w}) + bf4_to_f32((u32x2){yb.z, yb.w});
            float s1 = (y0[0] + y0[1]) + (y0[2] + y0[3]) + (y1[0] + y1[1]) + (y1[2] + y1[3]);
            s1 += __shfl_xor(s1, 1); s1 += __shfl_xor(s1, 2); s1 += __shfl_xor(s1, 4);
            const float mu = s1 * (1.f / 64.f); y0 = y0 - mu; y1 = y1 - mu;
            float s2 = (y0[0] * y0[0] + y0[1] * y0[1]) + (y0[2] * y0[2] + y0[3] * y0[3]) + (y1[0] * y1[0] + y1[1] * y1[1]) + (y1[2] * y1[2] + y1[3] * y1[3]);
            s2 += __shfl_xor(s2, 1); s2 += __shfl_xor(s2, 2); s2 += __shfl_xor(s2, 4);
            const float rs = rsqrtf(s2 * (1.f / 64.f) + 64e-5f);
            const f32x4 r0 = (y0 * rs * lg0 + lb0) * bf4_to_f32((u32x2){gt.x, gt.y}) + bf4_to_f32((u32x2){bg.x, bg.y});
            const f32x4 r1 = (y1 * rs * lg1 + lb1) * bf4_to_f32((u32x2){gt.z, gt.w}) + bf4_to_f32((u32x2){bg.z, bg.w});
            const u32x2 w0 = f32_to_bf4(r0), w1 = f32_to_bf4(r1);
            *(u32x4_t*)(MIX + (size_t)m * D + lane * 8) = (u32x4_t){w0.x, w0.y, w1.x, w1.y};
            const f32x4 o0 = bf4_to_f32((u32x2){of.x, of.y}) + bf4_to_f32((u32x2){ob.x, ob.y}), o1 = bf4_to_f32((u32x2){of.z, of.w}) + bf4_to_f32((u32x2){ob.z, ob.w});
            float q2 = (o0[0] * o0[0] + o0[1] * o0[1]) + (o0[2] * o0[2] + o0[3] * o0[3]) + (o1[0] * o1[0] + o1[1] * o1[1]) + (o1[2] * o1[2] + o1[3] * o1[3]);
            q2 += __shfl_xor(q2, 1); q2 += __shfl_xor(q2, 2); q2 += __shfl_xor(q2, 4); q2 += __shfl_xor(q2, 8);
            const float rq = rsqrtf(q2 * (1.f / 128.f) + 1e-5f);
            const f32x4 g0 = bf4_to_f32((u32x2){gg.x, gg.y}), g1 = bf4_to_f32((u32x2){gg.z, gg.w}); f32x4 e0, e1;
#pragma unroll
            for (int j = 0; j < 4; ++j) { e0[j] = o0[j] * rq * gn0[j] * (g0[j] * sigmoidf_(g0[j])); e1[j] = o1[j] * rq * gn1[j] * (g1[j] * sigmoidf_(g1[j])); }
            const u32x2 v0 = f32_to_bf4(e0), v1 = f32_to_bf4(e1);
            *(u32x4_t*)(MIX + (size_t)m * D + RW + lane * 8) = (u32x4_t){v0.x, v0.y, v1.x, v1.y};
        }
    }
    SEAM(PH_COMB);
    if (IN(PH_GOUT)) {
        pg8::Gemm g{MIX, WOT, M, D, D}; pg8::StaticOrder S; S.init(M, D, G, bx);
        pg8::EpiGateRes E{x_prompt, x_sample, M_P, outf, MOD, 2 * D};
        pg8::gemm_phase<pg8::EpiGateRes, pg8::StaticOrder, false, true>(lds, g, S, E);
    }
    SEAM(PH_GOUT);
    if (IN(PH_NORM2)) {
        {   LAS float* scr = (LAS float*)(lds + 40960 + wave * 8704);
            constexpr int I_1 = 16 * 128, I_2 = 64 * 32;
            const SrcPlain s_1{args.in[33], FF}, s_2{args.in[34], D};
            for (int it = gw; it < I_1 + I_2; it += NGW) { if (it < I_1) p0_transpose_item(s_1, D, 128, W1T, 0, scr, it, lane); else p0_transpose_item(s_2, FF, 32, W2T, 0, scr, it - I_1, lane); } }
        const float* g2n = args.in[11];
        LAS float* TG = (LAS float*)lds; LAS float* TS_ = TG + 5 * 1024;
        for (int e = tid; e < 5 * 1024; e += NWAVES * 64) { const int b = e >> 10, c = e & 1023; TG[e] = g2n[c] * (1.f + MOD[(size_t)b * NMOD + 4 * D + c]); TS_[e] = MOD[(size_t)b * NMOD + 3 * D + c]; }
        __syncthreads();
        for (int m = gw; m < M; m += NGW) { const int modi = m < M_P ? 0 : 1 + ((m - M_P) >> 11);
            norm_row_bf16(outf + (size_t)m * D, XN2 + (size_t)m * D, TG + modi * 1024, TS_ + modi * 1024, lane); }
        __syncthreads();
    }
    SEAM(PH_NORM2);
    if (IN(PH_MLP1)) {
        pg8::Gemm g{XN2, W1T, M, FF, D}; pg8::StaticOrder S; S.init(M, FF, G, bx);
        pg8::EpiBf16<2> E{HB, FF};
        pg8::gemm_phase<pg8::EpiBf16<2>, pg8::StaticOrder, true, true>(lds, g, S, E);
    }
    SEAM(PH_MLP1);
    if (IN(PH_MLP2)) {
        pg8::Gemm g{HB, W2T, M, D, FF}; pg8::StaticOrder S; S.init(M, D, G, bx);
        pg8::EpiGateRes E{outf, outf, M, outf, MOD, 5 * D};
        pg8::gemm_phase<pg8::EpiGateRes, pg8::StaticOrder, false, true>(lds, g, S, E);
    }
    SEAM(PH_MLP2);
    if (IN(PH_FINAL)) {
        const float* gf = args.in[35];
        f32x4 gv[4];
#pragma unroll
        for (int j = 0; j < 4; ++j) gv[j] = *((const f32x4*)gf + lane + 64 * j);
        for (int m = gw; m < M; m += NGW) { f32x4* xr = (f32x4*)(outf + (size_t)m * D) + lane; f32x4 v[4]; float s = 0.f;
#pragma unroll
            for (int j = 0; j < 4; ++j) { v[j] = xr[64 * j]; s += (v[j].x * v[j].x + v[j].y * v[j].y) + (v[j].z * v[j].z + v[j].w * v[j].w); }
            const float rs = rsqrtf(wave_sum(s) * (1.f / D) + 1e-6f);
#pragma unroll
            for (int j = 0; j < 4; ++j) xr[64 * j] = v[j] * rs * gv[j]; }
    }
#undef IN
#undef SEAM
}

#ifndef N_LAUNCHES
#define N_LAUNCHES 1
#endif
extern "C" void kernel_launch(void* const* d_in, const int* in_sizes, int n_in, void* d_out, int out_size, void* d_ws, size_t ws_size, hipStream_t stream) {
    static int grid = 0;
    if (grid == 0) {
        int dev = 0, cus = 0;
        if (hipGetDevice(&dev) != hipSuccess || hipDeviceGetAttribute(&cus, hipDeviceAttributeMultiprocessorCount, dev) != hipSuccess) { fprintf(stderr, "kernel_launch: device query failed\n"); grid = -1; return; }
        if (hipFuncSetAttribute((const void*)mega_fwd, hipFuncAttributeMaxDynamicSharedMemorySize, LDS_BYTES) != hipSuccess) { fprintf(stderr, "kernel_launch: hipFuncSetAttribute failed\n"); grid = -1; return; }
        int per_cu = 0;
        if (hipOccupancyMaxActiveBlocksPerMultiprocessor(&per_cu, (const void*)mega_fwd, NWAVES * 64, LDS_BYTES) != hipSuccess || per_cu < 1) fprintf(stderr, "kernel_launch: occupancy query reports %d\n", per_cu);
        (void)hipGetLastError();
        grid = cus;
    }
    if (grid < 0) return;
    (void)hipMemsetAsync(d_ws, 0, CTL_ZERO_BYTES, stream);
    Args a{};
    for (int i = 0; i < 36; ++i) a.in[i] = (const float*)d_in[i];
    a.out = (float*)d_out; a.ws = (unsigned char*)d_ws;
    if (N_LAUNCHES == 1) { a.ph_lo = PH_P0; a.ph_hi = PH_END; a.li = 0; hipLaunchKernelGGL(mega_fwd, dim3(grid), dim3(NWAVES * 64), LDS_BYTES, stream, a); }
    else for (int ph = 0; ph < PH_END; ++ph) { a.ph_lo = ph; a.ph_hi = ph + 1; a.li = 0; hipLaunchKernelGGL(mega_fwd, dim3(grid), dim3(NWAVES * 64), LDS_BYTES, stream, a); }
}
```

Before: 832.8 us.

## Stage scan inputs through an LDS ring with async global-to-LDS DMA

Replaces the register double-buffered RWKV and GLA chunk scans with ring-buffered versions that prefetch several chunks ahead into LDS using global_load_lds DMA and vmcnt waits. The aim is to hide the global-memory latency of the sequential scan. It also changes the workspace fragment layouts to 16-byte-per-lane packing so the DMA can use them. In the prep stage it spills the r/k/kk/v intermediates to LDS scratch instead of keeping them in registers, which lowers register pressure but enlarges per-wave scratch. A probe path for per-phase timing is added as well; it is compiled out by default.

```diff
diff --git a/kernel.hip b/kernel.hip
--- a/kernel.hip
+++ b/kernel.hip
@@ -424,47 +424,46 @@
 
 __device__ __forceinline__ f32x4 mm16(f32x4 xt, f32x4 y, f32x4 c) { return MFMA16(frag_lo(f32_to_bf4(xt)), frag_lo(f32_to_bf4(y)), c); }
 
-__device__ __forceinline__ void stageA_unit(int g, int wave, bf16_t* proj, const StageAW& W, LAS const unsigned char* lora, LAS unsigned char* scr, unsigned char* ws, unsigned char* dout, int lane) {
+constexpr int SCR_A = 13824;
+__device__ __forceinline__ void stageA_unit(int g, int wave, bf16_t* proj, const StageAW& W, LAS const unsigned char* lora, LAS unsigned char* scr, unsigned char* ws, unsigned char* dout, int lane, bool do_gate = true) {
     const int n = lane & 15, q = lane >> 4, m = g * 16 + n, h = wave; const bool sample = m >= M_P;
     const int qq = (lane >> 2) & 3, p4 = lane & 3;
     const f32x4 zero4 = {0.f, 0.f, 0.f, 0.f};
-    LAS unsigned char* TB0 = scr; LAS unsigned char* TB1 = scr + 2304; LAS unsigned char* TV = scr + 4608;
-    f32x4 rr[4], kx[4], vv[4], kk[4];
+    LAS unsigned char* TB0 = scr; LAS unsigned char* TB1 = scr + 2304; LAS unsigned char* TR = scr + 4608; LAS unsigned char* TK = scr + 6912; LAS unsigned char* TKK = scr + 9216; LAS unsigned char* TV = scr + 11520;
+    const int tcol = 4 * q * 2;
     {   const NbPtr P = nb_ptrs(proj, m);
         const int cb = h * 64 + 4 * q;
         const bf16_t* own = proj + (size_t)m * N1 + cb; const bf16_t *q0 = P.p0 + cb, *q1 = P.p1 + cb, *q2 = P.p2 + cb, *q3 = P.p3 + cb;
         const float* mup = W.mu_rkv + cb; const float* kkp = W.k_k + cb;
-        float ss = 0.f;
+        f32x4 kk[4]; float ss = 0.f;
 #pragma unroll
         for (int nt = 0; nt < 4; ++nt) {
+            f32x4 o3[3];
 #pragma unroll
             for (int qn = 0; qn < 3; ++qn) { const int off = qn * RW + 16 * nt;
                 const f32x4 x = bf4_to_f32(*(const u32x2*)(own + off));
                 f32x4 s = bf4_to_f32(*(const u32x2*)(q0 + off)) * P.w0 + bf4_to_f32(*(const u32x2*)(q1 + off)) * P.w1;
                 if (sample) s += bf4_to_f32(*(const u32x2*)(q2 + off)) * P.w2 + bf4_to_f32(*(const u32x2*)(q3 + off)) * P.w3;
-                const f32x4 mu = *(const f32x4*)(mup + off); const f32x4 o = x + mu * (s - x);
-                if (qn == 0) rr[nt] = o; else if (qn == 1) kx[nt] = o; else vv[nt] = o; }
-            kk[nt] = kx[nt] * *(const f32x4*)(kkp + 16 * nt);
+                const f32x4 mu = *(const f32x4*)(mup + off); o3[qn] = x + mu * (s - x); }
+            *(LAS u32x2*)(TR + n * TS + 32 * nt + tcol) = f32_to_bf4(o3[0]); *(LAS u32x2*)(TK + n * TS + 32 * nt + tcol) = f32_to_bf4(o3[1]); *(LAS u32x2*)(TV + n * TS + 32 * nt + tcol) = f32_to_bf4(o3[2]);
+            kk[nt] = o3[1] * *(const f32x4*)(kkp + 16 * nt);
             ss += (kk[nt][0] * kk[nt][0] + kk[nt][1] * kk[nt][1]) + (kk[nt][2] * kk[nt][2] + kk[nt][3] * kk[nt][3]);
             asm volatile("" ::: "memory");
         }
         ss += __shfl_xor(ss, 16); ss += __shfl_xor(ss, 32);
         const float rn = rsqrtf(fmaxf(ss, 1e-12f));
 #pragma unroll
-        for (int nt = 0; nt < 4; ++nt) { kk[nt] = kk[nt] * rn; *(LAS u32x2*)(TV + n * TS + (16 * nt + 4 * q) * 2) = f32_to_bf4(vv[nt]); }
+        for (int nt = 0; nt < 4; ++nt) *(LAS u32x2*)(TKK + n * TS + 32 * nt + tcol) = f32_to_bf4(kk[nt] * rn);
     }
     const size_t uh = (size_t)g * NH + h;
     LDS_WAIT(); asm volatile("" ::: "memory");
 #pragma unroll
-    for (int vs = 0; vs < 4; ++vs) *(u32x2*)(ws + WS_RV + ((uh * 4 + vs) * 64 + lane) * 8) = tr_read4(TV + (4 * q + qq) * TS + (16 * vs + 4 * p4) * 2);
+    for (int vs = 0; vs < 4; ++vs) *(u32x2*)(ws + WS_RV + ((uh * 2 + (vs >> 1)) * 64 + lane) * 16 + (vs & 1) * 8) = tr_read4(TV + (4 * q + qq) * TS + (16 * vs + 4 * p4) * 2);
     float rk_tok = 0.f;
 #pragma unroll 1
     for (int d = 0; d < 2; ++d) {
         const size_t ud = uh * 2 + d; const int nd = d ? 15 - n : n;
-        if (d) {
-#pragma unroll
-            for (int nt = 0; nt < 4; ++nt) { rr[nt] = row_mirror4(rr[nt]); kx[nt] = row_mirror4(kx[nt]); kk[nt] = row_mirror4(kk[nt]); } }
-        f32x4 lw[4], bb[4], kd[4]; float rks = 0.f;
+        float rks = 0.f; u32x2 pa[4], pr[4], pb[4], pk[4];
 #pragma unroll
         for (int nt = 0; nt < 4; ++nt) {
             const int chn = h * 64 + 16 * nt;
@@ -475,25 +474,21 @@
                 const bf16x8 aw = *(const bf16x8*)(W.w2t + ((size_t)d * RW + chn + n) * 64 + 32 * ks + 8 * q), aa = *(const bf16x8*)(W.a2t + ((size_t)d * RW + chn + n) * 64 + 32 * ks + 8 * q);
                 zw = MFMA16(aw, bw, zw); za = MFMA16(aa, ba, za);
             }
+            const f32x4 rr = bf4_to_f32(*(const LAS u32x2*)(TR + nd * TS + 32 * nt + tcol)), kx = bf4_to_f32(*(const LAS u32x2*)(TK + nd * TS + 32 * nt + tcol)), kk = bf4_to_f32(*(const LAS u32x2*)(TKK + nd * TS + 32 * nt + tcol));
             const f32x4 ka4 = *(const f32x4*)(W.k_a + chn + 4 * q), rk4 = *(const f32x4*)(W.r_k + chn + 4 * q);
-#pragma unroll
-            for (int r = 0; r < 4; ++r) { lw[nt][r] = -0.6065306597126334f * sigmoidf_(zw[r]); const float av = sigmoidf_(za[r]);
-                bb[nt][r] = kk[nt][r] * av; kd[nt][r] = kx[nt][r] * (1.f + (av - 1.f) * ka4[r]); rks += rr[nt][r] * kd[nt][r] * rk4[r]; }
+            f32x4 lw, bb, kd, cum, cumC;
+#pragma unroll
+            for (int r = 0; r < 4; ++r) { lw[r] = -0.6065306597126334f * sigmoidf_(zw[r]); const float av = sigmoidf_(za[r]);
+                bb[r] = kk[r] * av; kd[r] = kx[r] * (1.f + (av - 1.f) * ka4[r]); rks += rr[r] * kd[r] * rk4[r];
+                cum[r] = row_prefix(lw[r], n); cumC[r] = row_last(cum[r], lane); }
+            const f32x4 ex = exp4(cum - lw), e1 = exp4(cum), ei = exp4(-cum), ec = exp4(cumC - cum);
+            pa[nt] = f32_to_bf4(-(kk * ex)); pr[nt] = f32_to_bf4(rr * e1); pb[nt] = f32_to_bf4(bb * ei); pk[nt] = f32_to_bf4(kd * ei);
+            *(LAS u32x2*)(TB0 + n * TS + 32 * nt + tcol) = f32_to_bf4(bb * ec); *(LAS u32x2*)(TB1 + n * TS + 32 * nt + tcol) = f32_to_bf4(kd * ec);
+            if (n == 0) *(f32x4*)(ws + WS_RGC + (ud * 64 + 16 * nt + 4 * q) * 4) = exp4(cumC);
             asm volatile("" ::: "memory");
         }
         rks += __shfl_xor(rks, 16); rks += __shfl_xor(rks, 32);
         rk_tok += d ? __shfl_xor(rks, 15) : rks;
-        u32x2 pa[4], pr[4], pb[4], pk[4];
-#pragma unroll
-        for (int nt = 0; nt < 4; ++nt) {
-            f32x4 cum, cumC;
-#pragma unroll
-            for (int r = 0; r < 4; ++r) { cum[r] = row_prefix(lw[nt][r], n); cumC[r] = row_last(cum[r], lane); }
-            const f32x4 ex = exp4(cum - lw[nt]), e1 = exp4(cum), ei = exp4(-cum), ec = exp4(cumC - cum);
-            pa[nt] = f32_to_bf4(-(kk[nt] * ex)); pr[nt] = f32_to_bf4(rr[nt] * e1); pb[nt] = f32_to_bf4(bb[nt] * ei); pk[nt] = f32_to_bf4(kd[nt] * ei);
-            *(LAS u32x2*)(TB0 + n * TS + (16 * nt + 4 * q) * 2) = f32_to_bf4(bb[nt] * ec); *(LAS u32x2*)(TB1 + n * TS + (16 * nt + 4 * q) * 2) = f32_to_bf4(kd[nt] * ec);
-            if (n == 0) *(f32x4*)(ws + WS_RGC + (ud * 64 + 16 * nt + 4 * q) * 4) = exp4(cumC);
-        }
         bf16x8 fa[2], fr[2], fb[2], fk[2];
 #pragma unroll
         for (int ks = 0; ks < 2; ++ks) { fa[ks] = frag_2(pa[2 * ks], pa[2 * ks + 1]); fr[ks] = frag_2(pr[2 * ks], pr[2 * ks + 1]); fb[ks] = frag_2(pb[2 * ks], pb[2 * ks + 1]); fk[ks] = frag_2(pk[2 * ks], pk[2 * ks + 1]);
@@ -508,6 +503,7 @@
             LT[r] = row < n ? LT[r] : 0.f; LakT[r] = row < n ? LakT[r] : 0.f;
             MrbT[r] = row <= n ? MrbT[r] : 0.f; MrkT[r] = row <= n ? MrkT[r] : 0.f;
             I4[r] = row == n ? 1.f : 0.f; }
+        *(bf16x8*)(dout + DO_RSM + ((ud * 2 + 0) * 64 + lane) * 16) = frag_2(f32_to_bf4(MrbT), f32_to_bf4(MrkT));
         const f32x4 P2 = mm16(LT, L, zero4), P2T = mm16(L, LT, zero4);
         const f32x4 P4 = mm16(P2T, P2, zero4), P4T = mm16(P2, P2T, zero4);
         const f32x4 P8T = mm16(P4, P4T, zero4);
@@ -515,7 +511,6 @@
         const f32x4 T2 = mm16(P2T, T1, T1), T2T = mm16(T1, P2T, T1T);
         const f32x4 T4 = mm16(P4T, T2, T2), T4T = mm16(T2, P4T, T2T);
         const f32x4 T8T = mm16(T4, P8T, T4T);
-        *(bf16x8*)(dout + DO_RSM + ((ud * 2 + 0) * 64 + lane) * 16) = frag_2(f32_to_bf4(MrbT), f32_to_bf4(MrkT));
         *(bf16x8*)(dout + DO_RSM + ((ud * 2 + 1) * 64 + lane) * 16) = frag_2(f32_to_bf4(T8T), f32_to_bf4(LakT));
         LDS_WAIT(); asm volatile("" ::: "memory");
 #pragma unroll
@@ -523,35 +518,24 @@
             *(bf16x8*)(ws + WS_RBK + ((ud * 4 + kt) * 64 + lane) * 16) = frag_2(tb, tk); }
         LDS_WAIT(); asm volatile("" ::: "memory");
     }
-    u32x2 gpk[4], bgpk[4];
-#pragma unroll
-    for (int nt = 0; nt < 4; ++nt) { const int chn = h * 64 + 16 * nt; f32x4 gz = zero4;
-#pragma unroll
-        for (int ks = 0; ks < 4; ++ks) { const bf16x8 b = *(const LAS bf16x8*)(lora + n * LORA_RS + (256 + 32 * ks + 8 * q) * 2), a = *(const bf16x8*)(W.g2t + ((size_t)chn + n) * 128 + 32 * ks + 8 * q);
-            gz = MFMA16(a, b, gz); }
-        gpk[nt] = f32_to_bf4(gz); bgpk[nt] = f32_to_bf4(vv[nt] * gz * rk_tok); asm volatile("" ::: "memory"); }
     {   const int hg = wave >> 1, d = wave & 1, nd = d ? 15 - n : n; const size_t md = (size_t)g * 16 + nd;
         const size_t ud = ((size_t)g * GH + hg) * 2 + d, uhg = (size_t)g * GH + hg;
         LAS unsigned char* KT = scr; LAS unsigned char* VT = scr + 2304;
-        f32x4 lg[4];
+        u32x2 pq[4], pkh[4];
 #pragma unroll
         for (int nt = 0; nt < 4; ++nt) { const int cn = hg * 64 + 16 * nt; f32x4 z = *(const f32x4*)(W.gk_b + d * GQK + cn + 4 * q);
             bf16x8 b = *(const LAS bf16x8*)(lora + nd * LORA_RS + (384 + d * 16 + 8 * (q & 1)) * 2); if (q >= 2) b = (bf16x8){0, 0, 0, 0, 0, 0, 0, 0};
             const bf16x8 a = *(const bf16x8*)(W.gk2t + ((size_t)d * GQK + cn + n) * 32 + 8 * q);
             z = MFMA16(a, b, z);
-#pragma unroll
-            for (int r = 0; r < 4; ++r) lg[nt][r] = log_sigmoidf_(z[r]) * (1.f / 16.f); }
-        u32x2 pq[4], pkh[4];
-#pragma unroll
-        for (int nt = 0; nt < 4; ++nt) {
-            const f32x4 qv = bf4_to_f32(*(const u32x2*)(proj + md * N1 + C_GQ + hg * 64 + 16 * nt + 4 * q)), kv = bf4_to_f32(*(const u32x2*)(proj + md * N1 + C_GK + hg * 64 + 16 * nt + 4 * q));
+            const f32x4 qv = bf4_to_f32(*(const u32x2*)(proj + md * N1 + C_GQ + cn + 4 * q)), kv = bf4_to_f32(*(const u32x2*)(proj + md * N1 + C_GK + cn + 4 * q));
             f32x4 cum, cumC;
 #pragma unroll
-            for (int r = 0; r < 4; ++r) { cum[r] = row_prefix(lg[nt][r], n); cumC[r] = row_last(cum[r], lane); }
+            for (int r = 0; r < 4; ++r) { cum[r] = row_prefix(log_sigmoidf_(z[r]) * (1.f / 16.f), n); cumC[r] = row_last(cum[r], lane); }
             const f32x4 e1 = exp4(cum), ei = exp4(-cum), ec = exp4(cumC - cum);
             pq[nt] = f32_to_bf4(qv * e1 * 0.125f); pkh[nt] = f32_to_bf4(kv * ei);
-            *(LAS u32x2*)(KT + n * TS + (16 * nt + 4 * q) * 2) = f32_to_bf4(kv * ec);
+            *(LAS u32x2*)(KT + n * TS + 32 * nt + tcol) = f32_to_bf4(kv * ec);
             if (n == 0) *(f32x4*)(ws + WS_GGC + (ud * 64 + 16 * nt + 4 * q) * 4) = exp4(cumC);
+            asm volatile("" ::: "memory");
         }
         if (d == 0) {
 #pragma unroll
@@ -565,26 +549,112 @@
             at = MFMA16(fkh, fq, at); }
 #pragma unroll
         for (int r = 0; r < 4; ++r) at[r] = (4 * q + r <= n) ? at[r] : 0.f;
-        *(u32x2*)(ws + WS_GATT + (ud * 64 + lane) * 8) = f32_to_bf4(at);
+        *(bf16x8*)(ws + WS_GATT + (ud * 64 + lane) * 16) = frag_lo(f32_to_bf4(at));
         LDS_WAIT(); asm volatile("" ::: "memory");
 #pragma unroll
-        for (int kt = 0; kt < 4; ++kt) *(u32x2*)(ws + WS_GKT + ((ud * 4 + kt) * 64 + lane) * 8) = tr_read4(KT + (4 * q + qq) * TS + (16 * kt + 4 * p4) * 2);
+        for (int kt = 0; kt < 4; ++kt) *(u32x2*)(ws + WS_GKT + ((ud * 2 + (kt >> 1)) * 64 + lane) * 16 + (kt & 1) * 8) = tr_read4(KT + (4 * q + qq) * TS + (16 * kt + 4 * p4) * 2);
         if (d == 0) {
 #pragma unroll
-            for (int vs = 0; vs < 8; ++vs) *(u32x2*)(dout + DO_GV + ((uhg * 8 + vs) * 64 + lane) * 8) = tr_read4(VT + (4 * q + qq) * 272 + (16 * vs + 4 * p4) * 2);
+            for (int vs = 0; vs < 8; ++vs) *(u32x2*)(dout + DO_GV + ((uhg * 4 + (vs >> 1)) * 64 + lane) * 16 + (vs & 1) * 8) = tr_read4(VT + (4 * q + qq) * 272 + (16 * vs + 4 * p4) * 2);
         }
         LDS_WAIT(); asm volatile("" ::: "memory");
     }
+    u32x2 gpk[4], bgpk[4];
+#pragma unroll
+    for (int nt = 0; nt < 4; ++nt) { const int chn = h * 64 + 16 * nt; f32x4 gz = zero4;
+#pragma unroll
+        for (int ks = 0; ks < 4; ++ks) { const bf16x8 b = *(const LAS bf16x8*)(lora + n * LORA_RS + (256 + 32 * ks + 8 * q) * 2), a = *(const bf16x8*)(W.g2t + ((size_t)chn + n) * 128 + 32 * ks + 8 * q);
+            gz = MFMA16(a, b, gz); }
+        const f32x4 v4 = bf4_to_f32(*(const LAS u32x2*)(TV + n * TS + 32 * nt + tcol));
+        gpk[nt] = f32_to_bf4(gz); bgpk[nt] = f32_to_bf4(v4 * gz * rk_tok); asm volatile("" ::: "memory"); }
     __syncthreads();
+    if (do_gate)
 #pragma unroll
     for (int nt = 0; nt < 4; ++nt) { const int chn = h * 64 + 16 * nt + 4 * q;
         *(u32x2*)(proj + (size_t)m * N1 + C_GATE + chn) = gpk[nt]; *(u32x2*)(dout + DO_BG + ((size_t)m * RW + chn) * 2) = bgpk[nt]; }
 }
 
-__device__ __forceinline__ void gla_scan_unit(int unit, const unsigned char* ws, const unsigned char* dout, bf16_t* proj, const float* s_f, const float* s_b, float* os_f, float* os_b, int vs, int lane) {
+__device__ __forceinline__ void dma16(const void* gsrc_lane, LAS unsigned char* lds_block) { __builtin_amdgcn_global_load_lds((const unsigned*)gsrc_lane, (LAS unsigned*)lds_block, 16, 0, 0); }
+__device__ __forceinline__ void dma4(const void* gsrc_lane, LAS unsigned char* lds_block) { __builtin_amdgcn_global_load_lds((const unsigned*)gsrc_lane, (LAS unsigned*)lds_block, 4, 0, 0); }
+#define SCAN_WAIT_V(n) asm volatile("s_waitcnt vmcnt(" #n ")" ::: "memory")
+#define SCAN_BAR() do { asm volatile("" ::: "memory"); __builtin_amdgcn_s_barrier(); asm volatile("" ::: "memory"); } while (0)
+constexpr int RSLOT = 13 * 1024;
+constexpr int GSLOT = 10 * 1024;
+
+template <int D> __device__ __forceinline__ void rwkv_scan_ring(int unit, LAS unsigned char* ring, const unsigned char* ws, const unsigned char* dout, bf16_t* proj, const float* s_f, const float* s_b, float* os_f, float* os_b, int w4, int lane) {
+    const int d = unit & 1, h = (unit >> 1) & 7, bb = unit >> 4, vs = w4;
+    const bool sample = bb >= NB_P; const int b = sample ? bb - NB_P : bb, NC = (sample ? L_S : L_P) / 16, g0 = (sample ? M_P + b * L_S : b * L_P) / 16;
+    const int n = lane & 15, q = lane >> 4; const int vlane = d ? (3 - q) * 16 + n : lane;
+    const f32x4 zero4 = {0.f, 0.f, 0.f, 0.f};
+    const unsigned char* b0; const unsigned char* b1; const unsigned char* b2; size_t st0, st1, st2; int k0, k1, k2;
+    if (w4 == 0)      { b0 = ws + WS_RA;        st0 = 2048; k0 = 0; b1 = dout + DO_RSM;        st1 = 2048; k1 = 4; b2 = ws + WS_RBK + 2048; st2 = 4096; k2 = 8; }
+    else if (w4 == 1) { b0 = ws + WS_RA + 1024; st0 = 2048; k0 = 1; b1 = dout + DO_RSM + 1024; st1 = 2048; k1 = 5; b2 = ws + WS_RBK + 3072; st2 = 4096; k2 = 9; }
+    else if (w4 == 2) { b0 = ws + WS_RR;        st0 = 2048; k0 = 2; b1 = ws + WS_RBK;          st1 = 4096; k1 = 6; b2 = ws + WS_RV;         st2 = 0;    k2 = 10; }
+    else              { b0 = ws + WS_RR + 1024; st0 = 2048; k0 = 3; b1 = ws + WS_RBK + 1024;   st1 = 4096; k1 = 7; b2 = ws + WS_RV + 1024;  st2 = 0;    k2 = 11; }
+    f32x4 acc[4];
+    if (sample) { const float* s0 = (d ? s_b : s_f) + ((size_t)(b * NH + h) * 64 + 16 * vs + n) * 64 + 4 * q;
+#pragma unroll
+        for (int kt = 0; kt < 4; ++kt) acc[kt] = *(const f32x4*)(s0 + 16 * kt); }
+    else {
+#pragma unroll
+        for (int kt = 0; kt < 4; ++kt) acc[kt] = zero4; }
+    SCAN_WAIT_V(0); SCAN_BAR();
+#define RW_ISSUE(step, slot) do { const int s_ = (step) < NC ? (step) : NC - 1; const int g_ = g0 + (d ? NC - 1 - s_ : s_); const size_t ud_ = ((size_t)g_ * NH + h) * 2 + d, uh_ = (size_t)g_ * NH + h; \
+        LAS unsigned char* sl_ = ring + (slot) * RSLOT; \
+        dma16(b0 + ud_ * st0 + lane * 16, sl_ + k0 * 1024); dma16(b1 + ud_ * st1 + lane * 16, sl_ + k1 * 1024); \
+        dma16(b2 + (st2 ? ud_ * st2 : uh_ * 2048) + lane * 16, sl_ + k2 * 1024); dma4(ws + WS_RGC + ud_ * 256 + lane * 4, sl_ + 12 * 1024); } while (0)
+    int islot = 0;
+#pragma unroll 1
+    for (int s = 0; s < D - 1; ++s) { RW_ISSUE(s, islot); islot = islot + 1 == D ? 0 : islot + 1; }
+    int cslot = 0;
+#pragma unroll 1
+    for (int c = 0; c < NC; ++c) {
+        if (D == 2) SCAN_WAIT_V(0); else if (D == 3) SCAN_WAIT_V(4); else if (D == 4) SCAN_WAIT_V(8); else if (D == 5) SCAN_WAIT_V(12); else if (D == 6) SCAN_WAIT_V(16); else if (D == 7) SCAN_WAIT_V(20); else SCAN_WAIT_V(24);
+        SCAN_BAR();
+        RW_ISSUE(c + D - 1, islot); islot = islot + 1 == D ? 0 : islot + 1;
+        const LAS unsigned char* sl = ring + cslot * RSLOT; cslot = cslot + 1 == D ? 0 : cslot + 1;
+        const bf16x8 ra0 = *(const LAS bf16x8*)(sl + 0 * 1024 + lane * 16), ra1 = *(const LAS bf16x8*)(sl + 1 * 1024 + lane * 16);
+        const bf16x8 rr0 = *(const LAS bf16x8*)(sl + 2 * 1024 + lane * 16), rr1 = *(const LAS bf16x8*)(sl + 3 * 1024 + lane * 16);
+        const bf16x8 sm0 = *(const LAS bf16x8*)(sl + 4 * 1024 + lane * 16); const u32x4_t sm1 = *(const LAS u32x4_t*)(sl + 5 * 1024 + lane * 16);
+        u32x2 vv = *(const LAS u32x2*)(sl + (10 + (vs >> 1)) * 1024 + vlane * 16 + (vs & 1) * 8);
+        if (d) { const unsigned a0 = vv.x, a1 = vv.y; vv.x = (a1 >> 16) | (a1 << 16); vv.y = (a0 >> 16) | (a0 << 16); }
+        const int g = g0 + (d ? NC - 1 - c : c);
+        u32x4_t sb0, sb1;
+        sb0.x = cvtpk(acc[0][0], acc[0][1]); sb0.y = cvtpk(acc[0][2], acc[0][3]); sb0.z = cvtpk(acc[1][0], acc[1][1]); sb0.w = cvtpk(acc[1][2], acc[1][3]);
+        sb1.x = cvtpk(acc[2][0], acc[2][1]); sb1.y = cvtpk(acc[2][2], acc[2][3]); sb1.z = cvtpk(acc[3][0], acc[3][1]); sb1.w = cvtpk(acc[3][2], acc[3][3]);
+        const bf16x8 s0f = __builtin_bit_cast(bf16x8, sb0), s1f = __builtin_bit_cast(bf16x8, sb1), vlo = frag_lo(vv);
+        const u32x2 tlo = {sm1.x, sm1.y}, lak = {sm1.z, sm1.w};
+        f32x4 x = MFMA16(ra0, s0f, zero4); x = MFMA16(ra1, s1f, x); x = MFMA16(frag_lo(lak), vlo, x);
+        const f32x4 sa = MFMA16(frag_lo(tlo), frag_lo(f32_to_bf4(x)), zero4);
+        const bf16x8 sv = frag_2(f32_to_bf4(sa), vv);
+        f32x4 y = MFMA16(rr0, s0f, zero4); y = MFMA16(rr1, s1f, y); y = MFMA16(sm0, sv, y);
+#pragma unroll
+        for (int kt = 0; kt < 4; ++kt) { const bf16x8 bk = *(const LAS bf16x8*)(sl + (6 + kt) * 1024 + lane * 16); const f32x4 gc = *(const LAS f32x4*)(sl + 12 * 1024 + (16 * kt + 4 * q) * 4);
+            acc[kt] = MFMA16(bk, sv, acc[kt] * gc); }
+#pragma unroll
+        for (int r = 0; r < 4; ++r) { const int tau = 4 * q + r; const size_t mm = (size_t)g * 16 + (d ? 15 - tau : tau);
+            proj[mm * N1 + d * RW + h * 64 + 16 * vs + n] = (bf16_t)f2bf(y[r]); }
+    }
+#undef RW_ISSUE
+    SCAN_WAIT_V(0);
+    if (!sample) { float* os = (d ? os_b : os_f) + ((size_t)(b * NH + h) * 64 + 16 * vs + n) * 64 + 4 * q;
+#pragma unroll
+        for (int kt = 0; kt < 4; ++kt) *(f32x4*)(os + 16 * kt) = acc[kt]; }
+}
+__device__ __forceinline__ void scan_idle(int nc) { SCAN_WAIT_V(0); SCAN_BAR();
+#pragma unroll 1
+    for (int c = 0; c < nc; ++c) SCAN_BAR(); }
+
+template <int D> __device__ __forceinline__ void gla_scan_ring(int unit, LAS unsigned char* ring, const unsigned char* ws, const unsigned char* dout, bf16_t* proj, const float* s_f, const float* s_b, float* os_f, float* os_b, int vs, int lane) {
     const int d = unit & 1, hg = (unit >> 1) & 3, bb = unit >> 3;
     const bool sample = bb >= NB_P; const int b = sample ? bb - NB_P : bb, NC = (sample ? L_S : L_P) / 16, g0 = (sample ? M_P + b * L_S : b * L_P) / 16;
-    const int n = lane & 15, q = lane >> 4;
+    const int n = lane & 15, q = lane >> 4; const int vlane = d ? (3 - q) * 16 + n : lane;
+    const f32x4 zero4 = {0.f, 0.f, 0.f, 0.f};
+    const unsigned char* b0; size_t st0; bool byuh = false;
+    if (vs < 2)       { b0 = ws + WS_GQ + vs * 1024;          st0 = 2048; }
+    else if (vs < 4)  { b0 = ws + WS_GKT + (vs - 2) * 1024;   st0 = 2048; }
+    else if (vs == 4) { b0 = ws + WS_GATT;                    st0 = 1024; }
+    else              { b0 = dout + DO_GV + (vs - 5) * 1024;  st0 = 4096; byuh = true; }
     f32x4 acc[4];
     if (sample) { const float* s0 = (d ? s_b : s_f) + (size_t)(b * GH + hg) * 64 * 128 + 16 * vs + n;
 #pragma unroll
@@ -593,35 +663,42 @@
             for (int r = 0; r < 4; ++r) acc[kt][r] = s0[(size_t)(16 * kt + 4 * q + r) * 128]; }
     else {
 #pragma unroll
-        for (int kt = 0; kt < 4; ++kt) acc[kt] = (f32x4){0.f, 0.f, 0.f, 0.f}; }
-    const int vlane = d ? (3 - q) * 16 + n : lane;
+        for (int kt = 0; kt < 4; ++kt) acc[kt] = zero4; }
+    SCAN_WAIT_V(0); SCAN_BAR();
+#define GL_ISSUE(step, slot) do { const int s_ = (step) < NC ? (step) : NC - 1; const int g_ = g0 + (d ? NC - 1 - s_ : s_); const size_t ud_ = ((size_t)g_ * GH + hg) * 2 + d, uh_ = (size_t)g_ * GH + hg; \
+        LAS unsigned char* sl_ = ring + (slot) * GSLOT; \
+        dma16(b0 + (byuh ? uh_ : ud_) * st0 + lane * 16, sl_ + vs * 1024); \
+        if (vs == 0) dma16(dout + DO_GV + uh_ * 4096 + 3072 + lane * 16, sl_ + 8 * 1024); \
+        else if (vs == 1) dma4(ws + WS_GGC + ud_ * 256 + lane * 4, sl_ + 9 * 1024); \
+        else dma16(b0 + (byuh ? uh_ : ud_) * st0 + lane * 16, sl_ + vs * 1024); } while (0)
+    int islot = 0;
+#pragma unroll 1
+    for (int s = 0; s < D - 1; ++s) { GL_ISSUE(s, islot); islot = islot + 1 == D ? 0 : islot + 1; }
+    int cslot = 0;
+#pragma unroll 1
     for (int c = 0; c < NC; ++c) {
+        if (D == 2) SCAN_WAIT_V(0); else if (D == 3) SCAN_WAIT_V(2); else if (D == 4) SCAN_WAIT_V(4); else if (D == 5) SCAN_WAIT_V(6); else if (D == 6) SCAN_WAIT_V(8); else if (D == 7) SCAN_WAIT_V(10); else SCAN_WAIT_V(12);
+        SCAN_BAR();
+        GL_ISSUE(c + D - 1, islot); islot = islot + 1 == D ? 0 : islot + 1;
+        const LAS unsigned char* sl = ring + cslot * GSLOT; cslot = cslot + 1 == D ? 0 : cslot + 1;
+        const bf16x8 q0 = *(const LAS bf16x8*)(sl + 0 * 1024 + lane * 16), q1 = *(const LAS bf16x8*)(sl + 1 * 1024 + lane * 16), att = *(const LAS bf16x8*)(sl + 4 * 1024 + lane * 16);
+        u32x2 vv = *(const LAS u32x2*)(sl + (5 + (vs >> 1)) * 1024 + vlane * 16 + (vs & 1) * 8);
+        if (d) { const unsigned a0 = vv.x, a1 = vv.y; vv.x = (a1 >> 16) | (a1 << 16); vv.y = (a0 >> 16) | (a0 << 16); }
         const int g = g0 + (d ? NC - 1 - c : c);
-        const size_t ud = (size_t)(g * 4 + hg) * 2 + d, uh = (size_t)g * 4 + hg;
-        const bf16x8 q0 = *(const bf16x8*)(ws + WS_GQ + ((ud * 2 + 0) * 64 + lane) * 16), q1 = *(const bf16x8*)(ws + WS_GQ + ((ud * 2 + 1) * 64 + lane) * 16);
-        const u32x2 att = *(const u32x2*)(ws + WS_GATT + (ud * 64 + lane) * 8);
-        u32x2 kt4[4];
-#pragma unroll
-        for (int kt = 0; kt < 4; ++kt) kt4[kt] = *(const u32x2*)(ws + WS_GKT + ((ud * 4 + kt) * 64 + lane) * 8);
-        u32x2 vv = *(const u32x2*)(dout + DO_GV + ((uh * 8 + vs) * 64 + vlane) * 8);
-        if (d) { const unsigned a = vv.x, bq = vv.y; vv.x = (bq >> 16) | (bq << 16); vv.y = (a >> 16) | (a << 16); }
-        f32x4 gc[4];
-#pragma unroll
-        for (int kt = 0; kt < 4; ++kt) gc[kt] = *(const f32x4*)(ws + WS_GGC + (ud * 64 + 16 * kt + 4 * q) * 4);
         u32x4_t sb0, sb1;
         sb0.x = cvtpk(acc[0][0], acc[0][1]); sb0.y = cvtpk(acc[0][2], acc[0][3]); sb0.z = cvtpk(acc[1][0], acc[1][1]); sb0.w = cvtpk(acc[1][2], acc[1][3]);
         sb1.x = cvtpk(acc[2][0], acc[2][1]); sb1.y = cvtpk(acc[2][2], acc[2][3]); sb1.z = cvtpk(acc[3][0], acc[3][1]); sb1.w = cvtpk(acc[3][2], acc[3][3]);
         const bf16x8 vb = frag_lo(vv);
-        f32x4 o = {0.f, 0.f, 0.f, 0.f};
-        o = __builtin_amdgcn_mfma_f32_16x16x32_bf16(q0, __builtin_bit_cast(bf16x8, sb0), o, 0, 0, 0);
-        o = __builtin_amdgcn_mfma_f32_16x16x32_bf16(q1, __builtin_bit_cast(bf16x8, sb1), o, 0, 0, 0);
-        o = __builtin_amdgcn_mfma_f32_16x16x32_bf16(frag_lo(att), vb, o, 0, 0, 0);
-#pragma unroll
-        for (int kt = 0; kt < 4; ++kt) { acc[kt] = acc[kt] * gc[kt]; acc[kt] = __builtin_amdgcn_mfma_f32_16x16x32_bf16(frag_lo(kt4[kt]), vb, acc[kt], 0, 0, 0); }
-#pragma unroll
-        for (int r = 0; r < 4; ++r) { const int tau = 4 * q + r; const size_t m = (size_t)g * 16 + (d ? 15 - tau : tau);
-            proj[m * N1 + 1024 + d * 512 + hg * 128 + 16 * vs + n] = (bf16_t)f2bf(o[r]); }
-    }
+        f32x4 o = MFMA16(q0, __builtin_bit_cast(bf16x8, sb0), zero4); o = MFMA16(q1, __builtin_bit_cast(bf16x8, sb1), o); o = MFMA16(att, vb, o);
+#pragma unroll
+        for (int kt = 0; kt < 4; ++kt) { const u32x2 k4 = *(const LAS u32x2*)(sl + (2 + (kt >> 1)) * 1024 + lane * 16 + (kt & 1) * 8); const f32x4 gc = *(const LAS f32x4*)(sl + 9 * 1024 + (16 * kt + 4 * q) * 4);
+            acc[kt] = MFMA16(frag_lo(k4), vb, acc[kt] * gc); }
+#pragma unroll
+        for (int r = 0; r < 4; ++r) { const int tau = 4 * q + r; const size_t mm = (size_t)g * 16 + (d ? 15 - tau : tau);
+            proj[mm * N1 + 1024 + d * RW + hg * 128 + 16 * vs + n] = (bf16_t)f2bf(o[r]); }
+    }
+#undef GL_ISSUE
+    SCAN_WAIT_V(0);
     if (!sample) { float* os = (d ? os_b : os_f) + (size_t)(b * GH + hg) * 64 * 128 + 16 * vs + n;
 #pragma unroll
         for (int kt = 0; kt < 4; ++kt)
@@ -629,58 +706,6 @@
             for (int r = 0; r < 4; ++r) os[(size_t)(16 * kt + 4 * q + r) * 128] = acc[kt][r]; }
 }
 
-
-struct RFrag { bf16x8 ra0, ra1, rr0, rr1, sm0; u32x4_t sm1; bf16x8 bk0, bk1, bk2, bk3; u32x2 vv; f32x4 gc0, gc1, gc2, gc3; };
-__device__ __forceinline__ RFrag rwkv_load(const unsigned char* ws, const unsigned char* dout, size_t ud, size_t uh, int vs, int lane, int vlane, int q) {
-    RFrag f;
-    f.ra0 = *(const bf16x8*)(ws + WS_RA + ((ud * 2 + 0) * 64 + lane) * 16); f.ra1 = *(const bf16x8*)(ws + WS_RA + ((ud * 2 + 1) * 64 + lane) * 16);
-    f.rr0 = *(const bf16x8*)(ws + WS_RR + ((ud * 2 + 0) * 64 + lane) * 16); f.rr1 = *(const bf16x8*)(ws + WS_RR + ((ud * 2 + 1) * 64 + lane) * 16);
-    f.sm0 = *(const bf16x8*)(dout + DO_RSM + ((ud * 2 + 0) * 64 + lane) * 16); f.sm1 = *(const u32x4_t*)(dout + DO_RSM + ((ud * 2 + 1) * 64 + lane) * 16);
-    f.bk0 = *(const bf16x8*)(ws + WS_RBK + ((ud * 4 + 0) * 64 + lane) * 16); f.bk1 = *(const bf16x8*)(ws + WS_RBK + ((ud * 4 + 1) * 64 + lane) * 16);
-    f.bk2 = *(const bf16x8*)(ws + WS_RBK + ((ud * 4 + 2) * 64 + lane) * 16); f.bk3 = *(const bf16x8*)(ws + WS_RBK + ((ud * 4 + 3) * 64 + lane) * 16);
-    f.vv = *(const u32x2*)(ws + WS_RV + ((uh * 4 + vs) * 64 + vlane) * 8);
-    f.gc0 = *(const f32x4*)(ws + WS_RGC + (ud * 64 + 0 + 4 * q) * 4); f.gc1 = *(const f32x4*)(ws + WS_RGC + (ud * 64 + 16 + 4 * q) * 4);
-    f.gc2 = *(const f32x4*)(ws + WS_RGC + (ud * 64 + 32 + 4 * q) * 4); f.gc3 = *(const f32x4*)(ws + WS_RGC + (ud * 64 + 48 + 4 * q) * 4);
-    return f;
-}
-__device__ __forceinline__ void rwkv_scan_unit(int unit, const unsigned char* ws, const unsigned char* dout, bf16_t* proj, const float* s_f, const float* s_b, float* os_f, float* os_b, int vs, int lane) {
-    const int d = unit & 1, h = (unit >> 1) & 7, bb = unit >> 4;
-    const bool sample = bb >= NB_P; const int b = sample ? bb - NB_P : bb, NC = (sample ? L_S : L_P) / 16, g0 = (sample ? M_P + b * L_S : b * L_P) / 16;
-    const int n = lane & 15, q = lane >> 4; const int vlane = d ? (3 - q) * 16 + n : lane;
-    const f32x4 zero4 = {0.f, 0.f, 0.f, 0.f};
-    f32x4 acc[4];
-    if (sample) { const float* s0 = (d ? s_b : s_f) + ((size_t)(b * NH + h) * 64 + 16 * vs + n) * 64 + 4 * q;
-#pragma unroll
-        for (int kt = 0; kt < 4; ++kt) acc[kt] = *(const f32x4*)(s0 + 16 * kt); }
-    else {
-#pragma unroll
-        for (int kt = 0; kt < 4; ++kt) acc[kt] = zero4; }
-    RFrag cur = rwkv_load(ws, dout, ((size_t)(g0 + (d ? NC - 1 : 0)) * NH + h) * 2 + d, (size_t)(g0 + (d ? NC - 1 : 0)) * NH + h, vs, lane, vlane, q);
-    for (int c = 0; c < NC; ++c) {
-        const int g = g0 + (d ? NC - 1 - c : c);
-        const int c2 = c + 1 < NC ? c + 1 : c; const int g2 = g0 + (d ? NC - 1 - c2 : c2);
-        const RFrag nxt = rwkv_load(ws, dout, ((size_t)g2 * NH + h) * 2 + d, (size_t)g2 * NH + h, vs, lane, vlane, q);
-        u32x2 vv = cur.vv; if (d) { const unsigned a0 = vv.x, a1 = vv.y; vv.x = (a1 >> 16) | (a1 << 16); vv.y = (a0 >> 16) | (a0 << 16); }
-        u32x4_t sb0, sb1;
-        sb0.x = cvtpk(acc[0][0], acc[0][1]); sb0.y = cvtpk(acc[0][2], acc[0][3]); sb0.z = cvtpk(acc[1][0], acc[1][1]); sb0.w = cvtpk(acc[1][2], acc[1][3]);
-        sb1.x = cvtpk(acc[2][0], acc[2][1]); sb1.y = cvtpk(acc[2][2], acc[2][3]); sb1.z = cvtpk(acc[3][0], acc[3][1]); sb1.w = cvtpk(acc[3][2], acc[3][3]);
-        const bf16x8 s0f = __builtin_bit_cast(bf16x8, sb0), s1f = __builtin_bit_cast(bf16x8, sb1), vlo = frag_lo(vv);
-        const u32x2 tlo = {cur.sm1.x, cur.sm1.y}, lak = {cur.sm1.z, cur.sm1.w};
-        f32x4 x = MFMA16(cur.ra0, s0f, zero4); x = MFMA16(cur.ra1, s1f, x); x = MFMA16(frag_lo(lak), vlo, x);
-        const f32x4 sa = MFMA16(frag_lo(tlo), frag_lo(f32_to_bf4(x)), zero4);
-        const bf16x8 sv = frag_2(f32_to_bf4(sa), vv);
-        f32x4 y = MFMA16(cur.rr0, s0f, zero4); y = MFMA16(cur.rr1, s1f, y); y = MFMA16(cur.sm0, sv, y);
-        acc[0] = MFMA16(cur.bk0, sv, acc[0] * cur.gc0); acc[1] = MFMA16(cur.bk1, sv, acc[1] * cur.gc1);
-        acc[2] = MFMA16(cur.bk2, sv, acc[2] * cur.gc2); acc[3] = MFMA16(cur.bk3, sv, acc[3] * cur.gc3);
-#pragma unroll
-        for (int r = 0; r < 4; ++r) { const int tau = 4 * q + r; const size_t mm = (size_t)g * 16 + (d ? 15 - tau : tau);
-            proj[mm * N1 + d * RW + h * 64 + 16 * vs + n] = (bf16_t)f2bf(y[r]); }
-        cur = nxt;
-    }
-    if (!sample) { float* os = (d ? os_b : os_f) + ((size_t)(b * NH + h) * 64 + 16 * vs + n) * 64 + 4 * q;
-#pragma unroll
-        for (int kt = 0; kt < 4; ++kt) *(f32x4*)(os + 16 * kt) = acc[kt]; }
-}
 
 enum { PH_P0 = 0, PH_NORM1, PH_GEMM1, PH_PREP, PH_SCAN, PH_COMB, PH_GOUT, PH_NORM2, PH_MLP1, PH_MLP2, PH_FINAL, PH_END };
 struct Args { const float* in[36]; float* out; unsigned char* ws; int ph_lo, ph_hi, li, pad; };
@@ -756,18 +781,18 @@
             __syncthreads();
             stageA_lora(g, PROJ, lds, tid);
             __syncthreads();
-            stageA_unit(g, wave, PROJ, W, lds, lds + 16384 + wave * 8192, ws, dout, lane);
+            stageA_unit(g, wave, PROJ, W, lds, lds + 16384 + wave * SCR_A, ws, dout, lane, args.pad == 0);
         }
     }
     SEAM(PH_PREP);
     if (IN(PH_SCAN)) {
         const float *srf = args.in[3], *srb = args.in[4], *sgf = args.in[5], *sgb = args.in[6];
-        if (bx < 64) { if (wave < 4) rwkv_scan_unit(256 + bx, ws, dout, PROJ, srf, srb, OS_RF, OS_RB, wave, lane); }
-        else if (bx < 96) gla_scan_unit(128 + (bx - 64), ws, dout, PROJ, sgf, sgb, OS_GF, OS_GB, wave, lane);
+        if (bx < 64) { if (wave < 4) rwkv_scan_ring<8>(256 + bx, lds, ws, dout, PROJ, srf, srb, OS_RF, OS_RB, wave, lane); else scan_idle(L_S / 16); }
+        else if (bx < 96) gla_scan_ring<8>(128 + (bx - 64), lds, ws, dout, PROJ, sgf, sgb, OS_GF, OS_GB, wave, lane);
         else { const int nw = G - 96;
             for (int s = bx - 96; s < 256; s += nw) {
-                if (s < 128) rwkv_scan_unit(2 * s + (wave >> 2), ws, dout, PROJ, srf, srb, OS_RF, OS_RB, wave & 3, lane);
-                else gla_scan_unit(s - 128, ws, dout, PROJ, sgf, sgb, OS_GF, OS_GB, wave, lane); } }
+                if (s < 128) rwkv_scan_ring<4>(2 * s + (wave >> 2), lds + (wave >> 2) * (4 * RSLOT), ws, dout, PROJ, srf, srb, OS_RF, OS_RB, wave & 3, lane);
+                else gla_scan_ring<4>(s - 128, lds, ws, dout, PROJ, sgf, sgb, OS_GF, OS_GB, wave, lane); } }
     }
     SEAM(PH_SCAN);
     if (IN(PH_COMB)) {
@@ -868,6 +893,14 @@
     Args a{};
     for (int i = 0; i < 36; ++i) a.in[i] = (const float*)d_in[i];
     a.out = (float*)d_out; a.ws = (unsigned char*)d_ws;
+#if defined(PROBE_PHASE)
+    {
+        int li = 0;
+        a.ph_lo = PH_P0; a.ph_hi = PROBE_PHASE; a.li = li++; if (a.ph_hi > a.ph_lo) hipLaunchKernelGGL(mega_fwd, dim3(grid), dim3(NWAVES * 64), LDS_BYTES, stream, a);
+        for (int r = 0; r < PROBE_REPS; ++r) { a.ph_lo = PROBE_PHASE; a.ph_hi = PROBE_PHASE + 1; a.li = li++; a.pad = (r + 1 < PROBE_REPS) ? 1 : 0; hipLaunchKernelGGL(mega_fwd, dim3(grid), dim3(NWAVES * 64), LDS_BYTES, stream, a); }
+        a.pad = 0; a.ph_lo = PROBE_PHASE + 1; a.ph_hi = PH_END; a.li = li++; if (a.ph_hi > a.ph_lo) hipLaunchKernelGGL(mega_fwd, dim3(grid), dim3(NWAVES * 64), LDS_BYTES, stream, a);
+        return; }
+#endif
     if (N_LAUNCHES == 1) { a.ph_lo = PH_P0; a.ph_hi = PH_END; a.li = 0; hipLaunchKernelGGL(mega_fwd, dim3(grid), dim3(NWAVES * 64), LDS_BYTES, stream, a); }
     else for (int ph = 0; ph < PH_END; ++ph) { a.ph_lo = ph; a.ph_hi = ph + 1; a.li = 0; hipLaunchKernelGGL(mega_fwd, dim3(grid), dim3(NWAVES * 64), LDS_BYTES, stream, a); }
 }
```

Measured after the change: 765.3 us. 8.1% less time.
